# Performance work log

Measured on AMD Instinct MI355X. Metric: run time of the kernel, lower is better.

## Reference

```python
"""Hybrid diffusion / flow-matching backbone over latent tokens.

DEPTH layers, each: adaLN-modulated RMSNorm -> ONE combined input projection whose
columns are split among three parallel head groups (differential attention with 2-D
axial rotary | bidirectional HGRN2 gated linear recurrence | FNet 2-D Fourier mixing)
-> concatenation over head groups -> ONE output projection -> gated residual; then
adaLN-modulated RMSNorm -> gated ConvFFN -> gated residual. Context tokens form an
un-noised prefix processed by the same weights (modulated by c_ctx) and read only
context; latent tokens read context + latent.

Inputs:  x (BATCH, SEQ, D_MODEL), c (BATCH, D_MODEL), ctx (BATCH, CTX_LEN, D_MODEL),
         c_ctx (D_MODEL,), per-layer weights stacked over a leading DEPTH axis.
Output:  latent stream (BATCH, SEQ, D_MODEL) after the final RMSNorm.
"""
import math
import jax, jax.numpy as jnp
from jax import lax
import numpy as np

D_MODEL = 1024
BATCH = 8
SEQ = 2048
DEPTH = 2

GRID_W = 64
CTX_LEN = 256
N_HEADS_A = 4
DH_A = 64
DV_A = 2 * DH_A
WIDTH_A = N_HEADS_A * DV_A
N_HEADS_B = 4
DK_B = 64
DV_B = 64
WIDTH_BK = N_HEADS_B * DK_B
WIDTH_B = N_HEADS_B * DV_B
FN_GROUPS = 4
FN_GROUP_DIM = 64
WIDTH_C = FN_GROUPS * FN_GROUP_DIM
MIX_WIDTH = WIDTH_A + WIDTH_B + WIDTH_C
PROJ_SIZES = (WIDTH_A, WIDTH_A, WIDTH_A, WIDTH_BK, WIDTH_BK, WIDTH_BK, WIDTH_B, WIDTH_B, WIDTH_C)
PROJ_WIDTH = 3 * WIDTH_A + 3 * WIDTH_BK + 2 * WIDTH_B + WIDTH_C
D_FF = 2816
CONV_W = 3
Q_BLOCK = 128
CHUNK = 64
ROPE_BASE = 10000.0
EPS = 1e-6


def rms_norm(x, w):
    xf = x.astype(jnp.float32)
    y = xf * lax.rsqrt(jnp.mean(xf * xf, axis=-1, keepdims=True) + EPS)
    return (y * w.astype(jnp.float32)).astype(x.dtype)


def modulate(h, shift, scale):
    return h * (1 + scale) + shift


def flip(a):
    return jnp.flip(a, axis=1)


def axial_rope(rows):
    pos_r = jnp.repeat(jnp.arange(rows), GRID_W).astype(jnp.float32)
    pos_c = jnp.tile(jnp.arange(GRID_W), rows).astype(jnp.float32)
    half = DH_A // 2
    inv_freq = ROPE_BASE ** (-jnp.arange(0, half, 2, dtype=jnp.float32) / half)
    ang_r = pos_r[:, None] * inv_freq
    ang_c = pos_c[:, None] * inv_freq
    ang = jnp.concatenate([ang_r, ang_r, ang_c, ang_c], axis=-1)
    return jnp.cos(ang), jnp.sin(ang)


def _rotate_half(p):
    h = p.shape[-1] // 2
    return jnp.concatenate([-p[..., h:], p[..., :h]], axis=-1)


def apply_axial_rope(t, cos, sin):
    t_row, t_col = jnp.split(t, 2, axis=-1)
    rot = jnp.concatenate([_rotate_half(t_row), _rotate_half(t_col)], axis=-1)
    cos = cos[None, :, None, None, :]
    sin = sin[None, :, None, None, :]
    return (t * cos + rot * sin).astype(t.dtype)


def diff_attend(q, k, v, lam):
    s = jnp.einsum('bqhcd,bkhcd->bhcqk', q, k).astype(jnp.float32) * (DH_A ** -0.5)
    p = jax.nn.softmax(s, axis=-1)
    a = p[:, :, 0] - lam * p[:, :, 1]
    return jnp.einsum('bhqk,bkhd->bqhd', a, v.astype(jnp.float32))


def diff_attend_blocks(q, k, v, lam):
    b, l = q.shape[:2]
    nb = l // Q_BLOCK
    qb = q.reshape(b, nb, Q_BLOCK, N_HEADS_A, 2, DH_A).transpose(1, 0, 2, 3, 4, 5)
    o = lax.map(lambda blk: diff_attend(blk, k, v, lam), qb)
    return o.transpose(1, 0, 2, 3, 4).reshape(b, l, N_HEADS_A, DV_A)


def diff_head_norm(o, w, lam_init):
    b, l = o.shape[:2]
    return (rms_norm(o, w) * (1.0 - lam_init)).reshape(b, l, WIDTH_A)


def log_forget(z, lb):
    zf = z.astype(jnp.float32)
    return jnp.logaddexp(jnp.log(lb), jnp.log1p(-lb) + jax.nn.log_sigmoid(zf))


def hgrn_scan(q, k, v, logf, s0):
    b, l, h, _ = q.shape
    dv = v.shape[-1]
    nc = l // CHUNK

    def chunks(a):
        return a.reshape(b, nc, CHUNK, h, a.shape[-1]).transpose(1, 0, 3, 2, 4)

    lower = jnp.tril(jnp.ones((CHUNK, CHUNK), dtype=bool))[:, :, None]

    def step(state, blk):
        qc, kc, vc, gc = blk
        cum = jnp.cumsum(gc, axis=2)
        rel = jnp.where(lower, cum[:, :, :, None, :] - cum[:, :, None, :, :], -jnp.inf)
        scores = jnp.einsum('bhtd,bhsd,bhtsd->bhts', qc, kc, jnp.exp(rel))
        o = (jnp.einsum('bhts,bhsv->bhtv', scores, vc)
             + jnp.einsum('bhtd,bhdv->bhtv', qc * jnp.exp(cum), state))
        cum_end = cum[:, :, -1:, :]
        state = (jnp.exp(cum_end)[:, :, 0, :, None] * state
                 + jnp.einsum('bhsd,bhsv->bhdv', kc * jnp.exp(cum_end - cum), vc))
        return state, o

    state, o = lax.scan(step, s0, (chunks(q), chunks(k), chunks(v), chunks(logf)))
    return o.transpose(1, 0, 3, 2, 4).reshape(b, l, h, dv), state


def hgrn_final_state(k, v, logf):
    tail = flip(jnp.cumsum(flip(logf), axis=1)) - logf
    return jnp.einsum('blhk,blhv->bhkv', k * jnp.exp(tail), v)


def hgrn_bidir(m, s_fwd, s_bwd):
    o_f, st_f = hgrn_scan(m['qh'], m['kf'], m['vh'], m['gf'], s_fwd)
    o_b, st_b = hgrn_scan(flip(m['qh']), flip(m['kb']), flip(m['vh']), flip(m['gb']), s_bwd)
    return o_f + flip(o_b), st_f, st_b


def hgrn_out(o, og, w):
    b, l = o.shape[:2]
    return (rms_norm(o, w) * jax.nn.silu(og.astype(jnp.float32))).reshape(b, l, WIDTH_B)


def fourier_mix(u, w):
    b, l, _ = u.shape
    ug = u.astype(jnp.float32).reshape(b, l, FN_GROUPS, FN_GROUP_DIM)
    y = jnp.fft.fft2(ug, axes=(1, 3), norm='ortho').real.reshape(b, l, WIDTH_C)
    return y.astype(u.dtype) @ w


def conv_ffn(h, w_up, conv_w, conv_b, w_down):
    u = h @ w_up
    up = jnp.pad(u, ((0, 0), (1, 1), (0, 0)))
    u = up[:, :-2] * conv_w[0] + up[:, 1:-1] * conv_w[1] + up[:, 2:] * conv_w[2] + conv_b
    gate, val = jnp.split(u, 2, axis=-1)
    return (jax.nn.silu(gate) * val) @ w_down


def unpack(p, lb):
    b, l, _ = p.shape
    idx = np.cumsum(PROJ_SIZES)[:-1].tolist()
    qa, ka, va, qh, zf, zb, ih, gh, uf = jnp.split(p, idx, axis=-1)
    gf = log_forget(zf, lb[0]).reshape(b, l, N_HEADS_B, DK_B)
    gb = log_forget(zb, lb[1]).reshape(b, l, N_HEADS_B, DK_B)
    return {
        'qa': qa.reshape(b, l, N_HEADS_A, 2, DH_A),
        'ka': ka.reshape(b, l, N_HEADS_A, 2, DH_A),
        'va': va.reshape(b, l, N_HEADS_A, DV_A),
        'qh': qh.reshape(b, l, N_HEADS_B, DK_B).astype(jnp.float32),
        'gf': gf, 'gb': gb,
        'kf': -jnp.expm1(gf), 'kb': -jnp.expm1(gb),
        'vh': ih.reshape(b, l, N_HEADS_B, DV_B).astype(jnp.float32),
        'og': gh.reshape(b, l, N_HEADS_B, DV_B),
        'uf': uf,
    }


def merge(att, rec, four, w_out, dt):
    return jnp.concatenate([att.astype(dt), rec.astype(dt), four.astype(dt)], axis=-1) @ w_out


def setup_inputs(seed: int = 0) -> dict:
    key = jax.random.key(seed)
    ks = jax.random.split(key, 20)
    f32 = jnp.float32

    def nrm(k, shape, s):
        return s * jax.random.normal(k, shape, f32)

    return {
        'x': nrm(ks[0], (BATCH, SEQ, D_MODEL), 1.0),
        'c': nrm(ks[1], (BATCH, D_MODEL), 1.0),
        'ctx': nrm(ks[2], (BATCH, CTX_LEN, D_MODEL), 1.0),
        'c_ctx': nrm(ks[3], (D_MODEL,), 1.0),
        'w_ada': nrm(ks[4], (DEPTH, D_MODEL, 6 * D_MODEL), 0.5 * D_MODEL ** -0.5),
        'b_ada': nrm(ks[5], (DEPTH, 6 * D_MODEL), 0.02),
        'norm1_w': 1.0 + nrm(ks[6], (DEPTH, D_MODEL), 0.05),
        'norm2_w': 1.0 + nrm(ks[7], (DEPTH, D_MODEL), 0.05),
        'w_in': nrm(ks[8], (DEPTH, D_MODEL, PROJ_WIDTH), D_MODEL ** -0.5),
        'lam_qk': nrm(ks[9], (DEPTH, 4, DH_A), 0.1),
        'subln_w': 1.0 + nrm(ks[10], (DEPTH, DV_A), 0.05),
        'lb_param': nrm(ks[11], (DEPTH, 2, WIDTH_BK), 0.5),
        'hgrn_norm_w': 1.0 + nrm(ks[12], (DEPTH, DV_B), 0.05),
        'w_fnet': nrm(ks[13], (DEPTH, WIDTH_C, WIDTH_C), WIDTH_C ** -0.5),
        'w_out': nrm(ks[14], (DEPTH, MIX_WIDTH, D_MODEL), MIX_WIDTH ** -0.5),
        'w_up': nrm(ks[15], (DEPTH, D_MODEL, 2 * D_FF), D_MODEL ** -0.5),
        'conv_w': jnp.array([0.0, 1.0, 0.0], f32)[None, :, None] + nrm(ks[16], (DEPTH, CONV_W, 2 * D_FF), 0.2),
        'conv_b': nrm(ks[17], (DEPTH, 2 * D_FF), 0.02),
        'w_down': nrm(ks[18], (DEPTH, D_FF, D_MODEL), D_FF ** -0.5),
        'final_norm_w': 1.0 + nrm(ks[19], (D_MODEL,), 0.05),
    }


def reference(x, c, ctx, c_ctx, w_ada, b_ada, norm1_w, norm2_w, w_in, lam_qk, subln_w,
              lb_param, hgrn_norm_w, w_fnet, w_out, w_up, conv_w, conv_b, w_down, final_norm_w):
    b, l, _ = x.shape
    rows = l // GRID_W
    cos, sin = axial_rope(rows)
    lb_all = jnp.cumsum(jax.nn.softmax(lb_param.astype(jnp.float32), axis=0), axis=0)
    lb_all = lb_all - lb_all[0:1]
    c_act = jax.nn.silu(c)
    cc_act = jax.nn.silu(c_ctx)
    xc = ctx
    for li in range(DEPTH):
        last = li == DEPTH - 1
        dt = x.dtype
        mod = c_act @ w_ada[li] + b_ada[li]
        sh1, sc1, g1, sh2, sc2, g2 = jnp.split(mod[:, None, :], 6, axis=-1)
        mod_c = cc_act @ w_ada[li] + b_ada[li]
        sh1c, sc1c, g1c, sh2c, sc2c, g2c = jnp.split(mod_c[None, None, :], 6, axis=-1)
        lam_init = 0.8 - 0.6 * math.exp(-0.3 * li)
        lq1, lk1, lq2, lk2 = lam_qk[li].astype(jnp.float32)
        lam = jnp.exp(jnp.sum(lq1 * lk1)) - jnp.exp(jnp.sum(lq2 * lk2)) + lam_init

        m = unpack(modulate(rms_norm(x, norm1_w[li]), sh1, sc1) @ w_in[li], lb_all[li])
        mc = unpack(modulate(rms_norm(xc, norm1_w[li]), sh1c, sc1c) @ w_in[li], lb_all[li])

        k_all = jnp.concatenate([mc['ka'], apply_axial_rope(m['ka'], cos, sin)], axis=1)
        v_all = jnp.concatenate([mc['va'], m['va']], axis=1)
        att = diff_head_norm(diff_attend_blocks(apply_axial_rope(m['qa'], cos, sin), k_all, v_all, lam),
                             subln_w[li], lam_init)

        if last:
            s_f = hgrn_final_state(mc['kf'], mc['vh'], mc['gf'])
            s_b = hgrn_final_state(flip(mc['kb']), flip(mc['vh']), flip(mc['gb']))
        else:
            zeros = jnp.zeros((xc.shape[0], N_HEADS_B, DK_B, DV_B), jnp.float32)
            o_c, s_f, s_b = hgrn_bidir(mc, zeros, zeros)
        o_l, _, _ = hgrn_bidir(m, s_f, s_b)
        rec = hgrn_out(o_l, m['og'], hgrn_norm_w[li])

        four = fourier_mix(m['uf'], w_fnet[li])

        x = x + g1 * merge(att, rec, four, w_out[li], dt)
        x = x + g2 * conv_ffn(modulate(rms_norm(x, norm2_w[li]), sh2, sc2),
                              w_up[li], conv_w[li], conv_b[li], w_down[li])

        if not last:
            att_c = diff_head_norm(diff_attend(mc['qa'], mc['ka'], mc['va'], lam), subln_w[li], lam_init)
            rec_c = hgrn_out(o_c, mc['og'], hgrn_norm_w[li])
            four_c = fourier_mix(mc['uf'], w_fnet[li])
            xc = xc + g1c * merge(att_c, rec_c, four_c, w_out[li], dt)
            xc = xc + g2c * conv_ffn(modulate(rms_norm(xc, norm2_w[li]), sh2c, sc2c),
                                     w_up[li], conv_w[li], conv_b[li], w_down[li])
    return rms_norm(x, final_norm_w)
```

## Files before the change

kernel.hip:

```cpp
#include <hip/hip_runtime.h>
#include <hip/hip_cooperative_groups.h>
#include <cstdio>
#include <cstdint>
namespace pg8 {
#define PG8_LAS __attribute__((address_space(3)))
typedef unsigned short bf16_t;
typedef short bf16x8 __attribute__((ext_vector_type(8)));
typedef float f32x4 __attribute__((ext_vector_type(4)));
typedef unsigned u32x4 __attribute__((ext_vector_type(4)));
constexpr int BM = 256, BK = 64, HALF = 128, HTB = HALF * BK * 2  , STAGE_BYTES = 8 * HTB, NXCD = 8, WGM = 8;

__host__ __device__ __forceinline__ int lds_byte(int r, int c) { const int st = (r >> 4) * 2 + (c >> 5), rr = r & 15, cc = c & 31, ob = rr * 64 + cc * 2; return st * 1024 + (ob ^ (((ob >> 9) & 1) << 5)); }
__host__ __device__ __forceinline__ void stage_rc(int b, int& R, int& C) { const int st = b / 1024, sb = b % 1024, swz = sb ^ (((sb >> 9) & 1) << 5); R = (st >> 1) * 16 + swz / 64; C = (st & 1) * 32 + (swz % 64) / 2; }
__host__ __device__ __forceinline__ int perm32(int rho) { const int n = rho >> 4, i = rho & 15; return 8 * (i >> 2) + 4 * n + (i & 3); }

struct Unit { int pm, pn; };
struct Gemm { const bf16_t* A; const bf16_t* Bt; int M, N, K, pad; };

struct StaticOrder {
    int nM, nN, nwg, G, c;
    __host__ __device__ void init(int M, int N, int G_, int c_) { nM = M / BM; nN = N / BM; nwg = nM * nN; G = G_; c = c_; }
    __host__ __device__ bool next(int i, Unit& u) const {
        const long L = (long)i * G + c; if (L >= nwg) return false;
        int wgid = (int)L; { const int q = nwg / NXCD, r = nwg % NXCD, xcd = wgid % NXCD, off = wgid / NXCD; wgid = (xcd < r ? xcd * (q + 1) : r * (q + 1) + (xcd - r) * q) + off; }
        const int nig = WGM * nN, gid = wgid / nig, fm = gid * WGM, gsz = (nM - fm) < WGM ? (nM - fm) : WGM;
        u.pm = fm + ((wgid % nig) % gsz); u.pn = (wgid % nig) / gsz; return true;
    }
    __device__ __forceinline__ void a_ready(const Unit&) const {}
    __device__ __forceinline__ void done(const Unit&) const {}
};

template <class Epi, class Sched, bool ALIGN_EPI = false, bool SP2 = false>
__device__ __forceinline__ void gemm_phase(PG8_LAS unsigned char* lds, const Gemm g, const Sched& S, const Epi& E) {
    const int tid = threadIdx.x, wid = __builtin_amdgcn_readfirstlane(tid >> 6), lane = tid & 63, wr = wid >> 2, wc = wid & 3, fr = lane & 15, fq = lane >> 4;
    const int K = g.K, nt = K / BK;
    unsigned voffA[2], voffB[2];
#pragma unroll
    for (int i = 0; i < 2; ++i) { int R, C; stage_rc(tid * 16 + i * 8192, R, C); const int Rb = Epi::PERM ? ((R & ~31) + perm32(R & 31)) : R;
        voffA[i] = (unsigned)(R * K + C) * 2u; voffB[i] = (unsigned)(Rb * K + C) * 2u; }
    const size_t kstep = (size_t)(BK * 2);
    const size_t hstep = (size_t)HALF * K * 2;
    const size_t tstep = 2 * hstep;
    const unsigned ldsw = (unsigned)wid * 1024u;
    const int aoff = lds_byte(wr * 64 + fr, fq * 8), boff = lds_byte(wc * 32 + fr, fq * 8);
#define PG8_SA(b, h) (((b) * 2 + (h)) * HTB)
#define PG8_SB(b, h) ((4 + (b) * 2 + (h)) * HTB)
#define PG8_STAGE(bufoff, gbase, voff) do { _Pragma("unroll") for (int _i = 0; _i < 2; ++_i) \
        __builtin_amdgcn_global_load_lds((const unsigned*)((const char*)(gbase) + (voff)[_i]), (PG8_LAS unsigned*)(lds + (bufoff) + ldsw + _i * 8192), 16, 0, 0); } while (0)
#define PG8_LDA(dst, b, h) do { _Pragma("unroll") for (int m = 0; m < 4; ++m) _Pragma("unroll") for (int k = 0; k < 2; ++k) dst[m][k] = *(const PG8_LAS bf16x8*)(lds + PG8_SA(b, h) + aoff + m * 2048 + k * 1024); } while (0)
#define PG8_LDB(dst, b, h) do { _Pragma("unroll") for (int n = 0; n < 2; ++n) _Pragma("unroll") for (int k = 0; k < 2; ++k) dst[n][k] = *(const PG8_LAS bf16x8*)(lds + PG8_SB(b, h) + boff + n * 2048 + k * 1024); } while (0)
#define PG8_MMA(ai, bj, At, Bt) do { __builtin_amdgcn_s_setprio(1); _Pragma("unroll") for (int m = 0; m < 4; ++m) _Pragma("unroll") for (int n = 0; n < 2; ++n) _Pragma("unroll") for (int k = 0; k < 2; ++k) \
        acc[ai][bj][m][n] = __builtin_amdgcn_mfma_f32_16x16x32_bf16(Bt[n][k], At[m][k], acc[ai][bj][m][n], 0, 0, 0); __builtin_amdgcn_s_setprio(0); } while (0)
#define PG8_WAIT_V(n) asm volatile("s_waitcnt vmcnt(" #n ")" ::: "memory")
#define PG8_WAIT_L(n) asm volatile("s_waitcnt lgkmcnt(" #n ")" ::: "memory")
#define PG8_BAR __builtin_amdgcn_s_barrier()
#define PG8_SCHED __builtin_amdgcn_sched_barrier(0)
    Unit cur, nxt; int ui = 0;
    if (!S.next(0, cur)) return;
    f32x4 acc[2][2][4][2];
#pragma unroll
    for (int a = 0; a < 2; ++a)
#pragma unroll
        for (int b = 0; b < 2; ++b)
#pragma unroll
            for (int m = 0; m < 4; ++m)
#pragma unroll
                for (int n = 0; n < 2; ++n) acc[a][b][m][n] = (f32x4){0.f, 0.f, 0.f, 0.f};
    bf16x8 At[4][2], B0[2][2], B1[2][2];
    const char* cA = (const char*)g.A + (size_t)cur.pm * tstep; const char* cB = (const char*)g.Bt + (size_t)cur.pn * tstep;
    S.a_ready(cur);
    if constexpr (SP2) {
        PG8_STAGE(PG8_SB(0, 0), cB, voffB); PG8_STAGE(PG8_SB(0, 1), cB + hstep, voffB); PG8_STAGE(PG8_SA(0, 0), cA, voffA); PG8_STAGE(PG8_SA(0, 1), cA + hstep, voffA);
        if (wr == 1) PG8_BAR;
        PG8_WAIT_V(2); PG8_BAR;
        PG8_STAGE(PG8_SB(1, 0), cB + kstep, voffB); PG8_STAGE(PG8_SA(1, 0), cA + kstep, voffA); PG8_STAGE(PG8_SB(1, 1), cB + hstep + kstep, voffB);
        PG8_WAIT_V(6); PG8_BAR;
    } else {
        PG8_STAGE(PG8_SB(0, 0), cB, voffB); PG8_STAGE(PG8_SA(0, 0), cA, voffA); PG8_STAGE(PG8_SB(0, 1), cB + hstep, voffB); PG8_STAGE(PG8_SA(0, 1), cA + hstep, voffA);
        if (wr == 1) PG8_BAR;
        PG8_WAIT_V(4); PG8_BAR;
        PG8_STAGE(PG8_SB(1, 0), cB + kstep, voffB); PG8_STAGE(PG8_SA(1, 0), cA + kstep, voffA); PG8_STAGE(PG8_SB(1, 1), cB + hstep + kstep, voffB);
        PG8_WAIT_V(6); PG8_BAR;
    }
    for (;;) {
        const bool has_next = S.next(ui + 1, nxt);
        const char* nA = has_next ? (const char*)g.A + (size_t)nxt.pm * tstep : cA; const char* nB = has_next ? (const char*)g.Bt + (size_t)nxt.pn * tstep : cB;
        for (int t = 0; t < nt; t += 2) {
            const bool last = (t == nt - 2);
            const char* a1 = cA + (size_t)(t + 1) * kstep;
            const char* a2 = last ? nA : cA + (size_t)(t + 2) * kstep; const char* b2 = last ? nB : cB + (size_t)(t + 2) * kstep;
            const char* a3 = a2 + kstep; const char* b3 = b2 + kstep;
            if (last && has_next) S.a_ready(nxt);
            if constexpr (SP2) {
            PG8_LDB(B0, 0, 0); PG8_LDB(B1, 0, 1); PG8_SCHED; PG8_LDA(At, 0, 0); PG8_STAGE(PG8_SA(1, 1), a1 + hstep, voffA);
            PG8_WAIT_V(8); PG8_WAIT_L(0); PG8_BAR; PG8_MMA(0, 0, At, B0); PG8_MMA(0, 1, At, B1); PG8_BAR; PG8_SCHED;
            PG8_LDA(At, 0, 1); PG8_STAGE(PG8_SB(0, 0), b2, voffB); PG8_STAGE(PG8_SB(0, 1), b2 + hstep, voffB); PG8_STAGE(PG8_SA(0, 0), a2, voffA);
            PG8_WAIT_V(8); PG8_WAIT_L(0); PG8_BAR; PG8_MMA(1, 0, At, B0); PG8_MMA(1, 1, At, B1); PG8_BAR; PG8_SCHED;
            PG8_LDB(B0, 1, 0); PG8_LDB(B1, 1, 1); PG8_SCHED; PG8_LDA(At, 1, 0); PG8_STAGE(PG8_SA(0, 1), a2 + hstep, voffA);
            PG8_WAIT_V(8); PG8_WAIT_L(0); PG8_BAR; PG8_MMA(0, 0, At, B0); PG8_MMA(0, 1, At, B1); PG8_BAR; PG8_SCHED;
            PG8_LDA(At, 1, 1); PG8_STAGE(PG8_SB(1, 0), b3, voffB); PG8_STAGE(PG8_SB(1, 1), b3 + hstep, voffB); PG8_STAGE(PG8_SA(1, 0), a3, voffA);
            PG8_WAIT_V(8); PG8_WAIT_L(0); PG8_BAR; PG8_MMA(1, 0, At, B0); PG8_MMA(1, 1, At, B1); PG8_BAR; PG8_SCHED;
            } else {
            PG8_LDB(B0, 0, 0); PG8_SCHED; PG8_LDA(At, 0, 0); PG8_STAGE(PG8_SA(1, 1), a1 + hstep, voffA);
            PG8_WAIT_L(8); PG8_BAR; PG8_WAIT_L(0); PG8_MMA(0, 0, At, B0); PG8_BAR; PG8_SCHED;
            PG8_LDB(B1, 0, 1); PG8_STAGE(PG8_SB(0, 0), b2, voffB);
            PG8_BAR; PG8_WAIT_L(0); PG8_MMA(0, 1, At, B1); PG8_BAR;
            PG8_LDA(At, 0, 1); PG8_STAGE(PG8_SA(0, 0), a2, voffA);
            PG8_BAR; PG8_WAIT_L(0); PG8_MMA(1, 0, At, B0); PG8_BAR; PG8_SCHED;
            PG8_STAGE(PG8_SB(0, 1), b2 + hstep, voffB);
            PG8_WAIT_V(6); PG8_BAR; PG8_MMA(1, 1, At, B1); PG8_BAR;
            PG8_LDB(B0, 1, 0); PG8_SCHED; PG8_LDA(At, 1, 0); PG8_STAGE(PG8_SA(0, 1), a2 + hstep, voffA);
            PG8_WAIT_L(8); PG8_BAR; PG8_WAIT_L(0); PG8_MMA(0, 0, At, B0); PG8_BAR; PG8_SCHED;
            PG8_LDB(B1, 1, 1); PG8_STAGE(PG8_SB(1, 0), b3, voffB);
            PG8_BAR; PG8_WAIT_L(0); PG8_MMA(0, 1, At, B1); PG8_BAR;
            PG8_LDA(At, 1, 1); PG8_STAGE(PG8_SA(1, 0), a3, voffA);
            PG8_BAR; PG8_WAIT_L(0); PG8_MMA(1, 0, At, B0); PG8_BAR; PG8_SCHED;
            PG8_STAGE(PG8_SB(1, 1), b3 + hstep, voffB);
            PG8_WAIT_V(6); PG8_BAR; PG8_MMA(1, 1, At, B1); PG8_BAR;
            }
        }
        if constexpr (ALIGN_EPI) { if (wr == 0) PG8_BAR; }
        if constexpr (!Epi::AFTER_DRAIN) { E(acc, cur, wr, wc, fr, fq); S.done(cur); }
        if (!has_next) break;
#pragma unroll
        for (int a = 0; a < 2; ++a)
#pragma unroll
            for (int b = 0; b < 2; ++b)
#pragma unroll
                for (int m = 0; m < 4; ++m)
#pragma unroll
                    for (int n = 0; n < 2; ++n) acc[a][b][m][n] = (f32x4){0.f, 0.f, 0.f, 0.f};
        cur = nxt; cA = nA; cB = nB; ++ui;
        if constexpr (ALIGN_EPI) { if (wr == 1) PG8_BAR; }
    }
    PG8_WAIT_V(0);
    if constexpr (!ALIGN_EPI) { if (wr == 0) PG8_BAR; }
    PG8_BAR;
    if constexpr (Epi::AFTER_DRAIN) { E.fused(acc, cur, wr, wc, fr, fq, lds, wid, lane); S.done(cur); }
#undef PG8_SA
#undef PG8_SB
#undef PG8_STAGE
#undef PG8_LDA
#undef PG8_LDB
#undef PG8_MMA
#undef PG8_WAIT_V
#undef PG8_WAIT_L
#undef PG8_BAR
#undef PG8_SCHED
}
}

using pg8::bf16_t; using pg8::bf16x8; using pg8::f32x4;
typedef float f32x16 __attribute__((ext_vector_type(16)));
typedef short s16x4 __attribute__((ext_vector_type(4)));
typedef unsigned u32x4 __attribute__((ext_vector_type(4)));
typedef unsigned u32x2 __attribute__((ext_vector_type(2)));
#define LAS __attribute__((address_space(3)))

constexpr int DM = 1024, NB = 8, SEQ = 2048, CTX = 256, MLAT = NB * SEQ, MCTX = NB * CTX, MTOT = MLAT + MCTX;
constexpr int PW = 3072, DFF = 2816, KEYS = SEQ + CTX, NCH = 36  ;
constexpr float EPS = 1e-6f;
constexpr float QSCALE = 0.125f * 1.4426950408889634f;

constexpr size_t MiB = 1u << 20;
constexpr size_t WS_CTL = 0;
constexpr size_t WS_MOD = 64 * 1024;
constexpr size_t WS_LAM = 512 * 1024;
constexpr size_t WS_LB = WS_LAM + 256;
constexpr size_t WS_ROPE = WS_LB + 4096;
constexpr size_t WS_STATS = 1 * MiB;
constexpr size_t WS_WIN = 4 * MiB;
constexpr size_t WS_WOUT = 16 * MiB;
constexpr size_t WS_WUP = 21 * MiB;
constexpr size_t WS_WDOWN = 32 * MiB;
constexpr size_t WS_DFT = 38 * MiB;
constexpr size_t WS_DFTC = 46 * MiB;
constexpr size_t WS_CTXX = 47 * MiB;
constexpr size_t WS_H = 55 * MiB;
constexpr size_t WS_QA = 91 * MiB;
constexpr size_t WS_KC = 109 * MiB;
constexpr size_t WS_VT = 127 * MiB;
constexpr size_t WS_QH = 145 * MiB;
constexpr size_t WS_VH = 154 * MiB;
constexpr size_t WS_OG = 163 * MiB;
constexpr size_t WS_UU = 172 * MiB;
constexpr size_t WS_GF = 181 * MiB;
constexpr size_t WS_GB = 199 * MiB;
constexpr size_t WS_L = 217 * MiB;
constexpr size_t WS_DC = 235 * MiB;
constexpr size_t WS_BT = 236 * MiB;
constexpr size_t WS_BTC = 244 * MiB;
constexpr size_t WS_FOLD = 245 * MiB;
constexpr size_t WS_G = 91 * MiB;
constexpr size_t WS_UCH = 190 * MiB;
constexpr size_t WS_END = 248 * MiB;

__device__ __forceinline__ bf16_t f2bf(float f) { unsigned u = __float_as_uint(f); return (bf16_t)((u + 0x7fffu + ((u >> 16) & 1u)) >> 16); }
__device__ __forceinline__ float bf2f(bf16_t h) { return __uint_as_float(((unsigned)h) << 16); }
__device__ __forceinline__ unsigned pk2(float lo, float hi) { return (unsigned)f2bf(lo) | ((unsigned)f2bf(hi) << 16); }
__device__ __forceinline__ float silu_f(float v) { return v / (1.f + __expf(-v)); }
__device__ __forceinline__ float wave_sum(float v) {
#pragma unroll
    for (int o = 1; o < 64; o <<= 1) v += __shfl_xor(v, o);
    return v;
}

__global__ void k_small(const float* lam_qk, const float* lb_param, float* lam_out, float* lb_out, float* rope) {
    const int tid = threadIdx.x;
    if (tid < 2) {
        const float* p = lam_qk + tid * 256; float s1 = 0.f, s2 = 0.f;
        for (int i = 0; i < 64; ++i) { s1 += p[i] * p[64 + i]; s2 += p[128 + i] * p[192 + i]; }
        const float lam_init = 0.8f - 0.6f * expf(-0.3f * (float)tid);
        lam_out[tid] = expf(s1) - expf(s2) + lam_init; lam_out[2 + tid] = 1.f - lam_init;
    }
    for (int i = tid; i < 512; i += blockDim.x) {
        const float p0 = lb_param[i], p1 = lb_param[512 + i];
        lb_out[i] = 0.f; lb_out[512 + i] = 1.f / (1.f + expf(p0 - p1));
    }
    for (int i = tid; i < 1024; i += blockDim.x) {
        const int pos = i >> 4, j = i & 15;
        const double f = pow(10000.0, -(double)j / 16.0), a = (double)pos * f;
        rope[i] = (float)cos(a); rope[1024 + i] = (float)sin(a);
    }
}
__global__ void __launch_bounds__(512) k_adaln(const float* c, const float* cctx, const float* w_ada, const float* b_ada, float* mod) {
    __shared__ float cs[9][1024]; __shared__ float red[8][9][64];
    const int tid = threadIdx.x, li = blockIdx.x / 96, nb = blockIdx.x % 96, n = nb * 64 + (tid & 63), ks = tid >> 6;
    for (int i = tid; i < 9 * 1024; i += 512) { const int r = i >> 10, k = i & 1023; const float v = r < 8 ? c[r * 1024 + k] : cctx[k]; cs[r][k] = silu_f(v); }
    __syncthreads();
    float acc[9];
#pragma unroll
    for (int r = 0; r < 9; ++r) acc[r] = 0.f;
    const float* W = w_ada + (size_t)li * 1024 * 6144 + n;
    for (int k = ks * 128; k < ks * 128 + 128; ++k) { const float w = W[(size_t)k * 6144];
#pragma unroll
        for (int r = 0; r < 9; ++r) acc[r] += cs[r][k] * w; }
#pragma unroll
    for (int r = 0; r < 9; ++r) red[ks][r][tid & 63] = acc[r];
    __syncthreads();
    for (int i = tid; i < 9 * 64; i += 512) { const int r = i >> 6, nn = i & 63; float s = b_ada[li * 6144 + nb * 64 + nn];
        for (int q = 0; q < 8; ++q) s += red[q][r][nn];
        mod[((size_t)li * 9 + r) * 6144 + nb * 64 + nn] = s; }
}
__global__ void __launch_bounds__(256) k_fold(const float* w_fnet, const float* w_out, float* F) {
    const int li = blockIdx.z, i = blockIdx.y, n = blockIdx.x * 256 + threadIdx.x;
    __shared__ float wf[256];
    wf[threadIdx.x] = w_fnet[((size_t)li * 256 + i) * 256 + threadIdx.x];
    __syncthreads();
    const float* wo = w_out + ((size_t)li * 1024 + 768) * 1024 + n; float s = 0.f;
    for (int j = 0; j < 256; ++j) s += wf[j] * wo[(size_t)j * 1024];
    F[((size_t)li * 256 + i) * 1024 + n] = s;
}
__global__ void __launch_bounds__(256) k_transpose(const float* W, const float* W2, bf16_t* WT, int ksplit, int K, int N, int upperm) {
    __shared__ float t[32][33];
    const int n0 = blockIdx.x * 32, k0 = blockIdx.y * 32, tx = threadIdx.x & 31, ty = threadIdx.x >> 5;
    for (int i = ty; i < 32; i += 8) {
        const int np = n0 + tx; int col = np;
        if (upperm) { const int tile = np >> 8, w = np & 255; col = w < 128 ? tile * 128 + w : DFF + tile * 128 + (w - 128); }
        const int k = k0 + i;
        t[i][tx] = (k < ksplit) ? W[(size_t)k * N + col] : W2[(size_t)(k - ksplit) * N + col];
    }
    __syncthreads();
    for (int i = ty; i < 32; i += 8) WT[(size_t)(n0 + i) * K + k0 + tx] = f2bf(t[tx][i]);
}
__global__ void k_dftgen(bf16_t* A, int L) {
    const int idx = blockIdx.x * blockDim.x + threadIdx.x; if (idx >= L * L) return;
    const int lp = idx / L, kk = idx % L, h = L / 2; const int k = kk <= h ? kk : kk - h;
    const int ph = (int)(((long)k * lp) % L);
    float s, c; sincospif(2.0f * (float)ph / (float)L, &s, &c);
    const float sc = rsqrtf((float)L);
    A[idx] = f2bf(kk <= h ? c * sc : -s * sc);
}
__global__ void __launch_bounds__(512) k_normmod(const float* xlat, const float* xctx, const float* w, const float* mod, bf16_t* H, int shoff, int nrows) {
    const int lane = threadIdx.x & 63, row = blockIdx.x * 8 + (threadIdx.x >> 6); if (row >= nrows) return;
    const float* src = row < MLAT ? xlat + (size_t)row * DM : xctx + (size_t)(row - MLAT) * DM;
    const float* mv = mod + (size_t)(row < MLAT ? (row >> 11) : 8) * 6144 + shoff;
    f32x4 v[4]; float ss = 0.f;
#pragma unroll
    for (int j = 0; j < 4; ++j) { v[j] = *(const f32x4*)(src + (lane + 64 * j) * 4); ss += v[j][0] * v[j][0] + v[j][1] * v[j][1] + v[j][2] * v[j][2] + v[j][3] * v[j][3]; }
    const float rstd = rsqrtf(wave_sum(ss) * (1.f / DM) + EPS);
#pragma unroll
    for (int j = 0; j < 4; ++j) { const int c = (lane + 64 * j) * 4;
        const f32x4 wv = *(const f32x4*)(w + c), sh = *(const f32x4*)(mv + c), sc = *(const f32x4*)(mv + 1024 + c);
        float o[4];
#pragma unroll
        for (int e = 0; e < 4; ++e) o[e] = (v[j][e] * rstd * wv[e]) * (1.f + sc[e]) + sh[e];
        u32x2 pk; pk.x = pk2(o[0], o[1]); pk.y = pk2(o[2], o[3]);
        *(u32x2*)(H + (size_t)row * DM + c) = pk; }
}
__global__ void __launch_bounds__(512) k_finalnorm(float* x, const float* w, int nrows) {
    const int lane = threadIdx.x & 63, row = blockIdx.x * 8 + (threadIdx.x >> 6); if (row >= nrows) return;
    float* src = x + (size_t)row * DM;
    f32x4 v[4]; float ss = 0.f;
#pragma unroll
    for (int j = 0; j < 4; ++j) { v[j] = *(const f32x4*)(src + (lane + 64 * j) * 4); ss += v[j][0] * v[j][0] + v[j][1] * v[j][1] + v[j][2] * v[j][2] + v[j][3] * v[j][3]; }
    const float rstd = rsqrtf(wave_sum(ss) * (1.f / DM) + EPS);
#pragma unroll
    for (int j = 0; j < 4; ++j) { const int c = (lane + 64 * j) * 4; const f32x4 wv = *(const f32x4*)(w + c);
        f32x4 o; for (int e = 0; e < 4; ++e) o[e] = v[j][e] * rstd * wv[e];
        *(f32x4*)(src + c) = o; }
}

template <class F> __device__ __forceinline__ void epi_for_each(const f32x4 (&acc)[2][2][4][2], const pg8::Unit& u, int wr, int wc, int fr, int fq, F f) {
#pragma unroll
    for (int ai = 0; ai < 2; ++ai)
#pragma unroll
        for (int m = 0; m < 4; ++m) { const int row = u.pm * 256 + ai * 128 + wr * 64 + m * 16 + fr;
#pragma unroll
            for (int bj = 0; bj < 2; ++bj) { const int col = u.pn * 256 + bj * 128 + wc * 32 + fq * 8;
                float v[8];
#pragma unroll
                for (int e = 0; e < 4; ++e) { v[e] = acc[ai][bj][m][0][e]; v[4 + e] = acc[ai][bj][m][1][e]; }
                f(row, col, v); } }
}
__device__ __forceinline__ void store8_bf16(bf16_t* p, const float* v) { u32x4 w; w.x = pk2(v[0], v[1]); w.y = pk2(v[2], v[3]); w.z = pk2(v[4], v[5]); w.w = pk2(v[6], v[7]); *(u32x4*)p = w; }

struct EpiStoreBf16 {
    static constexpr bool PERM = true, AFTER_DRAIN = false;
    bf16_t* O; int ldc, pad;
    __device__ __forceinline__ void operator()(const f32x4 (&acc)[2][2][4][2], const pg8::Unit& u, int wr, int wc, int fr, int fq) const {
        epi_for_each(acc, u, wr, wc, fr, fq, [&](int row, int col, float* v) __attribute__((always_inline)) { store8_bf16(O + (size_t)row * ldc + col, v); });
    }
};
struct EpiDft {
    static constexpr bool PERM = true, AFTER_DRAIN = false;
    bf16_t* MIX; int rowbase, L;
    __device__ __forceinline__ void operator()(const f32x4 (&acc)[2][2][4][2], const pg8::Unit& u, int wr, int wc, int fr, int fq) const {
        epi_for_each(acc, u, wr, wc, fr, fq, [&](int row, int col, float* v) __attribute__((always_inline)) { const int b = col >> 8, ch = col & 255; store8_bf16(MIX + (size_t)(rowbase + b * L + row) * DM + 768 + ch, v); });
    }
};
struct EpiResid {
    static constexpr bool PERM = true, AFTER_DRAIN = false;
    const float* xin_lat; const float* xin_ctx; float* xout_lat; float* xout_ctx; const float* mod; int goff, pad;
    __device__ __forceinline__ void operator()(const f32x4 (&acc)[2][2][4][2], const pg8::Unit& u, int wr, int wc, int fr, int fq) const {
        const bool ctx = u.pm >= 64; const float* gv = mod + (size_t)(ctx ? 8 : (u.pm >> 3)) * 6144 + goff;
        const float* xi = ctx ? xin_ctx - (size_t)MLAT * DM : xin_lat; float* xo = ctx ? xout_ctx - (size_t)MLAT * DM : xout_lat;
        epi_for_each(acc, u, wr, wc, fr, fq, [&](int row, int col, float* v) __attribute__((always_inline)) {
            const size_t off = (size_t)row * DM + col; const f32x4 g0 = *(const f32x4*)(gv + col), g1 = *(const f32x4*)(gv + col + 4);
            const f32x4 x0 = *(const f32x4*)(xi + off), x1 = *(const f32x4*)(xi + off + 4); f32x4 o0, o1;
            for (int e = 0; e < 4; ++e) { o0[e] = x0[e] + g0[e] * v[e]; o1[e] = x1[e] + g1[e] * v[4 + e]; }
            *(f32x4*)(xo + off) = o0; *(f32x4*)(xo + off + 4) = o1; });
    }
};
__device__ __forceinline__ float log_forget(float z, float lb) {
    const float e = __expf(-fabsf(z)), r = __builtin_amdgcn_rcpf(1.f + e);
    if (lb <= 0.f) { const float l1p = e < 0.01f ? e * (1.f - e * (0.5f - e * 0.33333333f)) : __logf(1.f + e); return fminf(z, 0.f) - l1p; }
    const float k = (1.f - lb) * (z >= 0.f ? e * r : r);
    return k < 0.01f ? -k * (1.f + k * (0.5f + k * 0.33333333f)) : __logf(1.f - k);
}
struct EpiInProj {
    static constexpr bool PERM = true, AFTER_DRAIN = false;
    bf16_t *QA, *KC, *VT, *QH, *VH, *OG, *UU; float *GF, *GB; const float* rope; const float* lb;
    __device__ __forceinline__ void operator()(const f32x4 (&acc)[2][2][4][2], const pg8::Unit& u, int wr, int wc, int fr, int fq) const {
        const int pn = u.pn; const bool ctx = u.pm >= 64;
        if (pn < 4) {
            epi_for_each(acc, u, wr, wc, fr, fq, [&](int row, int col, float* v) __attribute__((always_inline)) {
                int b, t; if (ctx) { const int rc = row - MLAT; b = rc >> 8; t = rc & 255; } else { b = row >> 11; t = row & 2047; }
                if (!ctx) {
                    const int cl = col & 63, gi = cl >> 5, i0 = cl & 31, j0 = i0 & 15; const bool second = i0 >= 16;
                    const int pos = gi ? (t & 63) : (t >> 6);
                    const float* ct = rope + pos * 16 + j0; const f32x4 c0 = *(const f32x4*)ct, c1 = *(const f32x4*)(ct + 4), s0 = *(const f32x4*)(ct + 1024), s1 = *(const f32x4*)(ct + 1028);
#pragma unroll
                    for (int e = 0; e < 8; ++e) { const float pr = __shfl_xor(v[e], 32); const float cs = e < 4 ? c0[e & 3] : c1[e & 3], sn = e < 4 ? s0[e & 3] : s1[e & 3]; v[e] = second ? v[e] * cs + pr * sn : v[e] * cs - pr * sn; }
                }
                if (pn < 2) {
#pragma unroll
                    for (int e = 0; e < 8; ++e) v[e] *= QSCALE;
                    store8_bf16(QA + (size_t)row * 512 + col, v);
                } else store8_bf16(KC + (size_t)(b * KEYS + (ctx ? t : CTX + t)) * 512 + (col - 512), v);
                asm volatile("" ::: "memory"); });
        } else if (pn < 6) {
            epi_for_each(acc, u, wr, wc, fr, fq, [&](int row, int col, float* v) __attribute__((always_inline)) {
                int b, t; if (ctx) { const int rc = row - MLAT; b = rc >> 8; t = rc & 255; } else { b = row >> 11; t = row & 2047; }
                const int cc = col - 1024, hh = cc >> 7, dv = cc & 127, key = ctx ? t : CTX + t;
                bf16_t* p = VT + ((size_t)((b * 4 + hh) * 128 + dv)) * KEYS + key;
#pragma unroll
                for (int e = 0; e < 8; ++e) p[(size_t)e * KEYS] = f2bf(v[e]);
                asm volatile("" ::: "memory"); });
        } else if (pn == 7 || pn == 8) {
            const float* lbp0 = lb + (pn == 7 ? 0 : 256) - (pn == 7 ? 1792 : 2048); float* G0 = (pn == 7 ? GF : GB) - (pn == 7 ? 1792 : 2048);
            epi_for_each(acc, u, wr, wc, fr, fq, [&](int row, int col, float* v) __attribute__((always_inline)) {
                const float* lbp = lbp0 + col; float* G = G0 + (size_t)row * 256 + col;
                (void)lbp; f32x4 o0, o1;
#pragma unroll
                for (int e = 0; e < 4; ++e) { o0[e] = v[e]; o1[e] = v[4 + e]; }
                *(f32x4*)G = o0; *(f32x4*)(G + 4) = o1;
                asm volatile("" ::: "memory"); });
        } else {
            bf16_t* dst = pn == 6 ? QH : pn == 9 ? VH : pn == 10 ? OG : UU; const int c0 = pn * 256; const bool act = pn == 10;
            epi_for_each(acc, u, wr, wc, fr, fq, [&](int row, int col, float* v) __attribute__((always_inline)) {
                if (act) {
#pragma unroll
                    for (int e = 0; e < 8; ++e) v[e] = silu_f(v[e]);
                }
                store8_bf16(dst + (size_t)row * 256 + (col - c0), v);
                asm volatile("" ::: "memory"); });
        }
    }
};

template <class Epi> __global__ void __launch_bounds__(512, 2) k_gemm(pg8::Gemm g, Epi E) {
    extern __shared__ __attribute__((aligned(16))) unsigned char lds[];
    pg8::StaticOrder S; S.init(g.M, g.N, (int)gridDim.x, (int)blockIdx.x);
    pg8::gemm_phase<Epi, pg8::StaticOrder, true, true>((LAS unsigned char*)lds, g, S, E);
}

constexpr int KS_STRIDE = 272, VS_STRIDE = 136;
struct AttnArgs { const bf16_t* QA; const bf16_t* KC; const bf16_t* VT; float* STATS; bf16_t* MIX; const float* lamp; const float* subw; int nlat, nunits; };
template <int PASS> __device__ __forceinline__ void attn_unit(unsigned char* lds, const AttnArgs& A, int unit) {
    const int tid = threadIdx.x, lane = tid & 63, wid = tid >> 6, r32 = lane & 31, hi = lane >> 5;
    int b, h, qrow0, nkeys;
    if (unit < A.nlat) { b = unit >> 5; h = (unit >> 3) & 3; qrow0 = b * SEQ + (unit & 7) * 256; nkeys = KEYS; }
    else { const int uc = unit - A.nlat; b = uc >> 2; h = uc & 3; qrow0 = MLAT + b * CTX; nkeys = CTX; }
    unsigned char* Ks = lds; unsigned char* Vs = lds + 64 * KS_STRIDE;
    const int qrow = qrow0 + wid * 32 + r32;
    bf16x8 qf[2][4];
    { const bf16_t* qp = A.QA + (size_t)qrow * 512 + h * 128 + hi * 8;
#pragma unroll
      for (int c = 0; c < 2; ++c)
#pragma unroll
          for (int s = 0; s < 4; ++s) qf[c][s] = *(const bf16x8*)(qp + c * 64 + s * 16); }
    const float lam = A.lamp[0];
    float m0 = -1e30f, m1 = -1e30f, l0 = 0.f, l1 = 0.f, nM0 = 0.f, nM1 = 0.f;
    f32x16 O[4];
    if (PASS == 2) { nM0 = -A.STATS[(size_t)qrow * 8 + h * 2]; nM1 = -A.STATS[(size_t)qrow * 8 + h * 2 + 1];
#pragma unroll
        for (int d = 0; d < 4; ++d)
#pragma unroll
            for (int r = 0; r < 16; ++r) O[d][r] = 0.f; }
    const bf16_t* kbase = A.KC + (size_t)b * KEYS * 512 + h * 128;
    const bf16_t* vbase = A.VT + (size_t)((b * 4 + h) * 128) * KEYS;
    for (int t0 = 0; t0 < nkeys; t0 += 64) {
        __syncthreads();
#pragma unroll
        for (int i = 0; i < 2; ++i) { const int idx = tid + 512 * i, row = idx >> 4, ch = idx & 15;
            *(u32x4*)(Ks + row * KS_STRIDE + ch * 16) = *(const u32x4*)(kbase + (size_t)(t0 + row) * 512 + ch * 8); }
        if (PASS == 2) {
#pragma unroll
            for (int i = 0; i < 2; ++i) { const int idx = tid + 512 * i, row = idx >> 3, ch = idx & 7;
                const u32x4 w = *(const u32x4*)(vbase + (size_t)row * KEYS + t0 + ch * 8);
                u32x2 a, c2; a.x = w.x; a.y = w.y; c2.x = w.z; c2.y = w.w;
                *(u32x2*)(Vs + row * VS_STRIDE + ch * 16) = a; *(u32x2*)(Vs + row * VS_STRIDE + ch * 16 + 8) = c2; }
        }
        __syncthreads();
#pragma unroll
        for (int kb = 0; kb < 2; ++kb) {
            f32x16 S0, S1;
#pragma unroll
            for (int r = 0; r < 16; ++r) { S0[r] = nM0; S1[r] = nM1; }
            const unsigned char* kp = Ks + (kb * 32 + r32) * KS_STRIDE + hi * 16;
#pragma unroll
            for (int s = 0; s < 4; ++s) {
                const bf16x8 k0 = *(const bf16x8*)(kp + s * 32), k1 = *(const bf16x8*)(kp + 128 + s * 32);
                S0 = __builtin_amdgcn_mfma_f32_32x32x16_bf16(k0, qf[0][s], S0, 0, 0, 0);
                S1 = __builtin_amdgcn_mfma_f32_32x32x16_bf16(k1, qf[1][s], S1, 0, 0, 0);
            }
            if (PASS == 1) {
                float x0 = S0[0], x1 = S1[0];
#pragma unroll
                for (int r = 1; r < 16; ++r) { x0 = fmaxf(x0, S0[r]); x1 = fmaxf(x1, S1[r]); }
                x0 = fmaxf(x0, __shfl_xor(x0, 32)); x1 = fmaxf(x1, __shfl_xor(x1, 32));
                const float n0 = fmaxf(m0, x0), n1 = fmaxf(m1, x1);
                float a0 = 0.f, a1 = 0.f;
#pragma unroll
                for (int r = 0; r < 16; ++r) { a0 += __builtin_amdgcn_exp2f(S0[r] - n0); a1 += __builtin_amdgcn_exp2f(S1[r] - n1); }
                l0 = l0 * __builtin_amdgcn_exp2f(m0 - n0) + a0; l1 = l1 * __builtin_amdgcn_exp2f(m1 - n1) + a1; m0 = n0; m1 = n1;
            } else {
                bf16x8 pa[2];
#pragma unroll
                for (int sp = 0; sp < 2; ++sp) { float a[8];
#pragma unroll
                    for (int j = 0; j < 8; ++j) a[j] = __builtin_amdgcn_exp2f(S0[8 * sp + j]) - lam * __builtin_amdgcn_exp2f(S1[8 * sp + j]);
                    u32x4 w; w.x = pk2(a[0], a[1]); w.y = pk2(a[2], a[3]); w.z = pk2(a[4], a[5]); w.w = pk2(a[6], a[7]);
                    pa[sp] = __builtin_bit_cast(bf16x8, w); }
#pragma unroll
                for (int d = 0; d < 4; ++d)
#pragma unroll
                    for (int sp = 0; sp < 2; ++sp) {
                        const unsigned char* vp = Vs + (d * 32 + r32) * VS_STRIDE + (kb * 32 + 16 * sp + 4 * hi) * 2;
                        const s16x4 lo = *(const s16x4*)vp, hh = *(const s16x4*)(vp + 16);
                        const bf16x8 vf = (bf16x8){lo[0], lo[1], lo[2], lo[3], hh[0], hh[1], hh[2], hh[3]};
                        O[d] = __builtin_amdgcn_mfma_f32_32x32x16_bf16(vf, pa[sp], O[d], 0, 0, 0);
                    }
            }
        }
    }
    if (PASS == 1) {
        l0 += __shfl_xor(l0, 32); l1 += __shfl_xor(l1, 32);
        if (hi == 0) { A.STATS[(size_t)qrow * 8 + h * 2] = m0 + __log2f(l0); A.STATS[(size_t)qrow * 8 + h * 2 + 1] = m1 + __log2f(l1); }
    } else {
        float ss = 0.f;
#pragma unroll
        for (int d = 0; d < 4; ++d)
#pragma unroll
            for (int r = 0; r < 16; ++r) ss += O[d][r] * O[d][r];
        ss += __shfl_xor(ss, 32);
        const float sc = rsqrtf(ss * (1.f / 128.f) + EPS) * A.lamp[2];
        bf16_t* op = A.MIX + (size_t)qrow * DM + h * 128;
#pragma unroll
        for (int d = 0; d < 4; ++d)
#pragma unroll
            for (int g = 0; g < 4; ++g) { const int dv = d * 32 + 8 * g + 4 * hi; const f32x4 w = *(const f32x4*)(A.subw + dv);
                u32x2 pk; pk.x = pk2(O[d][4 * g] * sc * w[0], O[d][4 * g + 1] * sc * w[1]); pk.y = pk2(O[d][4 * g + 2] * sc * w[2], O[d][4 * g + 3] * sc * w[3]);
                *(u32x2*)(op + dv) = pk; }
    }
}
template <int PASS> __global__ void __launch_bounds__(512, 2) k_attn(AttnArgs A) {
    __shared__ __attribute__((aligned(16))) unsigned char lds[64 * KS_STRIDE + 128 * VS_STRIDE];
    for (int u = blockIdx.x; u < A.nunits; u += gridDim.x) attn_unit<PASS>(lds, A, u);
}

constexpr int LS = 72;
__device__ __forceinline__ int hg_row(int b, int dir, int cs, int i) {
    int p = cs * 64 + i;
    if (p < CTX) return MLAT + b * CTX + (dir ? CTX - 1 - p : p);
    p -= CTX; return b * SEQ + (dir ? SEQ - 1 - p : p);
}
__device__ __forceinline__ f32x4 mm_tile(const bf16_t* A, const bf16_t* Bt, int tm, int tn, int lane, f32x4 acc) {
    const int r = lane & 15, q = lane >> 4;
#pragma unroll
    for (int ks = 0; ks < 2; ++ks) {
        const bf16x8 a = *(const bf16x8*)(A + (tm * 16 + r) * LS + ks * 32 + q * 8), b = *(const bf16x8*)(Bt + (tn * 16 + r) * LS + ks * 32 + q * 8);
        acc = __builtin_amdgcn_mfma_f32_16x16x32_bf16(a, b, acc, 0, 0, 0);
    }
    return acc;
}
struct HgArgs { const bf16_t* QH; const bf16_t* VH; const bf16_t* OG; const float* GF; const float* GB; bf16_t* L; float* DC; bf16_t* MIX; const float* wn; const float* lb; int nunits, pad; };
__global__ void __launch_bounds__(512) k_hgrn_h1(HgArgs A) {
    __shared__ __attribute__((aligned(16))) bf16_t K2t[64 * LS]; __shared__ __attribute__((aligned(16))) bf16_t Vt[64 * LS]; __shared__ float part[8][64];
    const int tid = threadIdx.x, lane = tid & 63, wid = tid >> 6, d = tid & 63, p8 = tid >> 6;
    for (int unit = blockIdx.x; unit < A.nunits; unit += gridDim.x) {
        const int seq = unit / NCH, cs = unit % NCH, dir = seq & 1, bh = seq >> 1, b = bh >> 2, h = bh & 3;
        const float* G = dir ? A.GB : A.GF; const float lbv = A.lb[dir * 256 + h * 64 + d];
        float g[8], c[8]; int rows[8];
#pragma unroll
        for (int e = 0; e < 8; ++e) { rows[e] = hg_row(b, dir, cs, 8 * p8 + e); g[e] = log_forget(G[(size_t)rows[e] * 256 + h * 64 + d], lbv); }
        c[0] = g[0];
#pragma unroll
        for (int e = 1; e < 8; ++e) c[e] = c[e - 1] + g[e];
        __syncthreads();
        part[p8][d] = c[7];
        __syncthreads();
        float off = 0.f, tot = 0.f;
#pragma unroll
        for (int p = 0; p < 8; ++p) { const float x = part[p][d]; tot += x; if (p < p8) off += x; }
#pragma unroll
        for (int e = 0; e < 8; ++e) { const float cc = c[e] + off; const float k = -expm1f(g[e]); K2t[d * LS + 8 * p8 + e] = f2bf(k * __expf(tot - cc)); }
#pragma unroll
        for (int e = 0; e < 8; ++e) Vt[d * LS + 8 * p8 + e] = A.VH[(size_t)rows[e] * 256 + h * 64 + d];
        if (p8 == 0) A.DC[(size_t)unit * 64 + d] = __expf(tot);
        __syncthreads();
        const int tm = wid >> 1; bf16_t* Lp = A.L + (size_t)unit * 4096;
#pragma unroll
        for (int j = 0; j < 2; ++j) { const int tn = 2 * (wid & 1) + j; f32x4 acc = {0.f, 0.f, 0.f, 0.f};
            acc = mm_tile(Vt, K2t, tm, tn, lane, acc);
#pragma unroll
            for (int r = 0; r < 4; ++r) Lp[(tm * 16 + 4 * (lane >> 4) + r) * 64 + tn * 16 + (lane & 15)] = f2bf(acc[r]); }
    }
}
__global__ void __launch_bounds__(256) k_hgrn_scan(bf16_t* L, const float* DC) {
    const int idx = blockIdx.x * 256 + threadIdx.x, seq = idx >> 12, e = idx & 4095, d = e & 63;
    float S = 0.f;
    for (int cs = 0; cs < NCH; ++cs) { const size_t o = ((size_t)seq * NCH + cs) * 4096 + e; const float lv = bf2f(L[o]); L[o] = f2bf(S); S = DC[((size_t)seq * NCH + cs) * 64 + d] * S + lv; }
}
__global__ void __launch_bounds__(512) k_hgrn_h3(HgArgs A, int nlat) {
    __shared__ __attribute__((aligned(16))) bf16_t Q1[64 * LS]; __shared__ __attribute__((aligned(16))) bf16_t K1[64 * LS]; __shared__ __attribute__((aligned(16))) bf16_t Q2[64 * LS];
    __shared__ __attribute__((aligned(16))) bf16_t Vt[64 * LS]; __shared__ __attribute__((aligned(16))) bf16_t St[64 * LS]; __shared__ __attribute__((aligned(16))) bf16_t Sm[64 * LS];
    __shared__ float part[8][64]; __shared__ float Ol[64][65];
    const int tid = threadIdx.x, lane = tid & 63, wid = tid >> 6, d = tid & 63, p8 = tid >> 6;
    for (int unit = blockIdx.x; unit < A.nunits; unit += gridDim.x) {
        int b, h, J; bool ctx;
        if (unit < nlat) { ctx = false; b = unit >> 7; h = (unit >> 5) & 3; J = unit & 31; } else { const int uc = unit - nlat; ctx = true; b = uc >> 4; h = (uc >> 2) & 3; J = uc & 3; }
        for (int dir = 0; dir < 2; ++dir) {
            const int cs = ctx ? (dir ? 3 - J : J) : (dir ? 4 + 31 - J : 4 + J);
            const int seq = (b * 4 + h) * 2 + dir; const float* G = dir ? A.GB : A.GF; const float lbv = A.lb[dir * 256 + h * 64 + d];
            float g[8], c[8]; int rows[8];
#pragma unroll
            for (int e = 0; e < 8; ++e) { rows[e] = hg_row(b, dir, cs, 8 * p8 + e); g[e] = log_forget(G[(size_t)rows[e] * 256 + h * 64 + d], lbv); }
            c[0] = g[0];
#pragma unroll
            for (int e = 1; e < 8; ++e) c[e] = c[e - 1] + g[e];
            __syncthreads();
            part[p8][d] = c[7];
            __syncthreads();
            float off = 0.f, R = 0.f;
#pragma unroll
            for (int p = 0; p < 8; ++p) { const float x = part[p][d]; if (p < 4) R += x; if (p < p8) off += x; }
            const bf16_t* Sp = A.L + ((size_t)seq * NCH + cs) * 4096;
#pragma unroll
            for (int e = 0; e < 8; ++e) { const int i = 8 * p8 + e; const float cc = c[e] + off, k = -expm1f(g[e]), q = bf2f(A.QH[(size_t)rows[e] * 256 + h * 64 + d]);
                Q1[i * LS + d] = f2bf(q * __expf(cc - R)); K1[i * LS + d] = f2bf(k * __expf(R - cc)); Q2[i * LS + d] = f2bf(q * __expf(cc));
                Vt[d * LS + i] = A.VH[(size_t)rows[e] * 256 + h * 64 + d];
                St[i * LS + d] = Sp[i * 64 + d]; }
            __syncthreads();
            const int tm = wid >> 1, q4 = lane >> 4, r16 = lane & 15;
#pragma unroll
            for (int j = 0; j < 2; ++j) { const int tn = 2 * (wid & 1) + j; f32x4 acc = {0.f, 0.f, 0.f, 0.f};
                acc = mm_tile(Q1, K1, tm, tn, lane, acc);
#pragma unroll
                for (int r = 0; r < 4; ++r) { const int t = tm * 16 + 4 * q4 + r, s = tn * 16 + r16; Sm[t * LS + s] = f2bf(s <= t ? acc[r] : 0.f); } }
            __syncthreads();
#pragma unroll
            for (int j = 0; j < 2; ++j) { const int tn = 2 * (wid & 1) + j; f32x4 acc = {0.f, 0.f, 0.f, 0.f};
                acc = mm_tile(Sm, Vt, tm, tn, lane, acc);
                acc = mm_tile(Q2, St, tm, tn, lane, acc);
#pragma unroll
                for (int r = 0; r < 4; ++r) { const int t = tm * 16 + 4 * q4 + r, v = tn * 16 + r16;
                    if (dir == 0) Ol[t][v] = acc[r]; else Ol[63 - t][v] += acc[r]; } }
            __syncthreads();
        }
        {
            const int tk = tid >> 3, v0 = (tid & 7) * 8; const int row = ctx ? MLAT + b * CTX + J * 64 + tk : b * SEQ + J * 64 + tk;
            float o[8], ss = 0.f;
#pragma unroll
            for (int e = 0; e < 8; ++e) { o[e] = Ol[tk][v0 + e]; ss += o[e] * o[e]; }
            ss += __shfl_xor(ss, 1); ss += __shfl_xor(ss, 2); ss += __shfl_xor(ss, 4);
            const float rstd = rsqrtf(ss * (1.f / 64.f) + EPS);
            const u32x4 ogw = *(const u32x4*)(A.OG + (size_t)row * 256 + h * 64 + v0);
            const unsigned og[4] = {ogw.x, ogw.y, ogw.z, ogw.w};
#pragma unroll
            for (int e = 0; e < 8; ++e) { const float gt = __uint_as_float((e & 1) ? (og[e >> 1] & 0xffff0000u) : (og[e >> 1] << 16)); o[e] = o[e] * rstd * A.wn[v0 + e] * gt; }
            store8_bf16(A.MIX + (size_t)row * DM + 512 + h * 64 + v0, o);
        }
    }
}

__global__ void __launch_bounds__(512) k_dftprep(const bf16_t* UU, int rowbase, int L, bf16_t* Bt) {
    __shared__ float F[32][256]; __shared__ float T[2][64];
    const int tid = threadIdx.x, ntile = L / 32, b = blockIdx.x / ntile, k0 = (blockIdx.x % ntile) * 32, hL = L / 2;
    if (tid < 64) { float s, c; sincospif((float)tid / 32.f, &s, &c); T[0][tid] = c * 0.125f; T[1][tid] = s * 0.125f; }
    for (int i = tid; i < 32 * 256; i += 512) { const int r = i >> 8, ch = i & 255, kk = k0 + r; const int k = kk <= hL ? kk : kk - hL;
        const float a = bf2f(UU[(size_t)(rowbase + b * L + k) * 256 + ch]);
        float f;
        if (k == 0 || k == hL) f = a; else { const float bb = bf2f(UU[(size_t)(rowbase + b * L + L - k) * 256 + ch]); f = kk <= hL ? a + bb : a - bb; }
        F[r][ch] = f; }
    __syncthreads();
    const int ch = tid >> 1, half = tid & 1, g = ch >> 6, cp = ch & 63;
    float o[16];
#pragma unroll
    for (int i = 0; i < 16; ++i) o[i] = 0.f;
    for (int c = 0; c < 64; ++c) { const int ph = (c * cp) & 63; const float tc = T[0][ph], ts = T[1][ph];
#pragma unroll
        for (int i = 0; i < 16; ++i) { const int r = 16 * half + i; o[i] += F[r][g * 64 + c] * ((k0 + r) <= hL ? tc : ts); } }
    bf16_t* op = Bt + (size_t)(b * 256 + ch) * L + k0 + 16 * half;
    store8_bf16(op, o); store8_bf16(op + 8, o + 8);
}

__global__ void __launch_bounds__(256) k_convgate(const bf16_t* U, int nrows, int seqlen, const float* conv_w, const float* conv_b, bf16_t* G, int grow0) {
    const int idx = blockIdx.x * 256 + threadIdx.x; const int r = idx / 352, j0 = (idx % 352) * 8; if (r >= nrows) return;
    const int t = r % seqlen; const bool hp = t > 0, hn = t < seqlen - 1;
    const int cg = (j0 >> 7) * 256 + (j0 & 127), cv = cg + 128;
    float og[8];
    const bf16_t* up = U + (size_t)r * 5632;
    u32x4 z; z.x = z.y = z.z = z.w = 0u;
    const u32x4 g1 = *(const u32x4*)(up + cg), v1 = *(const u32x4*)(up + cv);
    const u32x4 g0 = hp ? *(const u32x4*)(up - 5632 + cg) : z, v0 = hp ? *(const u32x4*)(up - 5632 + cv) : z;
    const u32x4 g2 = hn ? *(const u32x4*)(up + 5632 + cg) : z, v2 = hn ? *(const u32x4*)(up + 5632 + cv) : z;
    const unsigned G0[4] = {g0.x, g0.y, g0.z, g0.w}, G1[4] = {g1.x, g1.y, g1.z, g1.w}, G2[4] = {g2.x, g2.y, g2.z, g2.w};
    const unsigned V0[4] = {v0.x, v0.y, v0.z, v0.w}, V1[4] = {v1.x, v1.y, v1.z, v1.w}, V2[4] = {v2.x, v2.y, v2.z, v2.w};
#pragma unroll
    for (int e = 0; e < 8; ++e) {
        const int jg = j0 + e, jv = DFF + j0 + e;
#define UNPK(W) __uint_as_float((e & 1) ? (W[e >> 1] & 0xffff0000u) : (W[e >> 1] << 16))
        const float a = conv_w[jg] * UNPK(G0) + conv_w[2 * DFF + jg] * UNPK(G1) + conv_w[4 * DFF + jg] * UNPK(G2) + conv_b[jg];
        const float c = conv_w[jv] * UNPK(V0) + conv_w[2 * DFF + jv] * UNPK(V1) + conv_w[4 * DFF + jv] * UNPK(V2) + conv_b[jv];
#undef UNPK
        og[e] = silu_f(a) * c;
    }
    store8_bf16(G + (size_t)(grow0 + r) * DFF + j0, og);
}

#define LAUNCH_CHECK(what) do { hipError_t e_ = hipPeekAtLastError(); if (e_ != hipSuccess) fprintf(stderr, "kernel_launch: %s failed: %s\n", what, hipGetErrorName(e_)); } while (0)
template <class Epi> static void launch_gemm(const pg8::Gemm& g, const Epi& E, hipStream_t stream) {
    static bool attr = false;
    if (!attr) { (void)hipFuncSetAttribute((const void*)k_gemm<Epi>, hipFuncAttributeMaxDynamicSharedMemorySize, pg8::STAGE_BYTES); attr = true; }
    const int units = (g.M / 256) * (g.N / 256); const int grid = units < 256 ? units : 256;
    hipLaunchKernelGGL(k_gemm<Epi>, dim3(grid), dim3(512), pg8::STAGE_BYTES, stream, g, E);
    LAUNCH_CHECK("gemm");
}

extern "C" void kernel_launch(void* const* d_in, const int* in_sizes, int n_in, void* d_out, int out_size, void* d_ws, size_t ws_size, hipStream_t stream) {
    if (n_in != 20 || ws_size < WS_END || out_size != MLAT * DM) { fprintf(stderr, "kernel_launch: unexpected sizes (n_in %d, ws %zu, out %d)\n", n_in, ws_size, out_size); return; }
    const float* x = (const float*)d_in[0]; const float* c = (const float*)d_in[1]; const float* ctx = (const float*)d_in[2]; const float* c_ctx = (const float*)d_in[3];
    const float* w_ada = (const float*)d_in[4]; const float* b_ada = (const float*)d_in[5]; const float* norm1_w = (const float*)d_in[6]; const float* norm2_w = (const float*)d_in[7];
    const float* w_in = (const float*)d_in[8]; const float* lam_qk = (const float*)d_in[9]; const float* subln_w = (const float*)d_in[10]; const float* lb_param = (const float*)d_in[11];
    const float* hgrn_norm_w = (const float*)d_in[12]; const float* w_fnet = (const float*)d_in[13]; const float* w_out = (const float*)d_in[14]; const float* w_up = (const float*)d_in[15];
    const float* conv_w = (const float*)d_in[16]; const float* conv_b = (const float*)d_in[17]; const float* w_down = (const float*)d_in[18]; const float* final_norm_w = (const float*)d_in[19];
    unsigned char* ws = (unsigned char*)d_ws; float* out = (float*)d_out;
    float* MOD = (float*)(ws + WS_MOD); float* LAM = (float*)(ws + WS_LAM); float* LB = (float*)(ws + WS_LB); float* ROPE = (float*)(ws + WS_ROPE); float* STATS = (float*)(ws + WS_STATS);
    bf16_t* WIN = (bf16_t*)(ws + WS_WIN); bf16_t* WOUT = (bf16_t*)(ws + WS_WOUT); bf16_t* WUP = (bf16_t*)(ws + WS_WUP); bf16_t* WDOWN = (bf16_t*)(ws + WS_WDOWN);
    bf16_t* DFT = (bf16_t*)(ws + WS_DFT); bf16_t* DFTC = (bf16_t*)(ws + WS_DFTC); float* CTXX = (float*)(ws + WS_CTXX); bf16_t* H = (bf16_t*)(ws + WS_H); bf16_t* MIX = H;
    bf16_t* QA = (bf16_t*)(ws + WS_QA); bf16_t* KC = (bf16_t*)(ws + WS_KC); bf16_t* VT = (bf16_t*)(ws + WS_VT); bf16_t* QH = (bf16_t*)(ws + WS_QH); bf16_t* VH = (bf16_t*)(ws + WS_VH);
    bf16_t* OG = (bf16_t*)(ws + WS_OG); bf16_t* UU = (bf16_t*)(ws + WS_UU); float* GF = (float*)(ws + WS_GF); float* GB = (float*)(ws + WS_GB);
    bf16_t* LBUF = (bf16_t*)(ws + WS_L); float* DC = (float*)(ws + WS_DC); bf16_t* BT = (bf16_t*)(ws + WS_BT); bf16_t* BTC = (bf16_t*)(ws + WS_BTC); float* FOLD = (float*)(ws + WS_FOLD);
    bf16_t* GBUF = (bf16_t*)(ws + WS_G); bf16_t* UCH = (bf16_t*)(ws + WS_UCH);

    hipLaunchKernelGGL(k_small, dim3(1), dim3(256), 0, stream, lam_qk, lb_param, LAM, LB, ROPE);
    hipLaunchKernelGGL(k_adaln, dim3(192), dim3(512), 0, stream, c, c_ctx, w_ada, b_ada, MOD);
    hipLaunchKernelGGL(k_fold, dim3(4, 256, 2), dim3(256), 0, stream, w_fnet, w_out, FOLD);
    for (int li = 0; li < 2; ++li) {
        hipLaunchKernelGGL(k_transpose, dim3(PW / 32, DM / 32), dim3(256), 0, stream, w_in + (size_t)li * DM * PW, (const float*)nullptr, WIN + (size_t)li * PW * DM, DM, DM, PW, 0);
        hipLaunchKernelGGL(k_transpose, dim3(DM / 32, DM / 32), dim3(256), 0, stream, w_out + (size_t)li * DM * DM, (const float*)(FOLD + (size_t)li * 256 * DM), WOUT + (size_t)li * DM * DM, 768, DM, DM, 0);
    }
    hipLaunchKernelGGL(k_dftgen, dim3(SEQ * SEQ / 256), dim3(256), 0, stream, DFT, SEQ);
    hipLaunchKernelGGL(k_dftgen, dim3(CTX * CTX / 256), dim3(256), 0, stream, DFTC, CTX);
    LAUNCH_CHECK("prologue");

    for (int li = 0; li < 2; ++li) {
        const bool last = li == 1; const float* mod = MOD + (size_t)li * 9 * 6144;
        const float* xl = li == 0 ? x : out; const float* xc = li == 0 ? ctx : CTXX;
        hipLaunchKernelGGL(k_transpose, dim3(2 * DFF / 32, DM / 32), dim3(256), 0, stream, w_up + (size_t)li * DM * 2 * DFF, (const float*)nullptr, WUP, DM, DM, 2 * DFF, 1);
        hipLaunchKernelGGL(k_transpose, dim3(DM / 32, DFF / 32), dim3(256), 0, stream, w_down + (size_t)li * DFF * DM, (const float*)nullptr, WDOWN, DFF, DFF, DM, 0);
        hipLaunchKernelGGL(k_normmod, dim3(MTOT / 8), dim3(512), 0, stream, xl, xc, norm1_w + li * DM, mod, H, 0, MTOT);
        { pg8::Gemm g{H, WIN + (size_t)li * PW * DM, MTOT, PW, DM}; EpiInProj E{QA, KC, VT, QH, VH, OG, UU, GF, GB, ROPE, LB + li * 512}; launch_gemm(g, E, stream); }
        { AttnArgs A{QA, KC, VT, STATS, MIX, LAM + li, subln_w + li * 128, 256, last ? 256 : 288};
          hipLaunchKernelGGL(k_attn<1>, dim3(A.nunits), dim3(512), 0, stream, A);
          hipLaunchKernelGGL(k_attn<2>, dim3(A.nunits), dim3(512), 0, stream, A); LAUNCH_CHECK("attn"); }
        { HgArgs A{QH, VH, OG, GF, GB, LBUF, DC, MIX, hgrn_norm_w + li * 64, LB + li * 512, 64 * NCH};
          hipLaunchKernelGGL(k_hgrn_h1, dim3(1024), dim3(512), 0, stream, A);
          hipLaunchKernelGGL(k_hgrn_scan, dim3(64 * 4096 / 256), dim3(256), 0, stream, LBUF, (const float*)DC);
          A.nunits = last ? 1024 : 1024 + 128;
          hipLaunchKernelGGL(k_hgrn_h3, dim3(A.nunits), dim3(512), 0, stream, A, 1024); LAUNCH_CHECK("hgrn"); }
        hipLaunchKernelGGL(k_dftprep, dim3(NB * SEQ / 32), dim3(512), 0, stream, (const bf16_t*)UU, 0, SEQ, BT);
        { pg8::Gemm g{DFT, BT, SEQ, NB * 256, SEQ}; EpiDft E{MIX, 0, SEQ}; launch_gemm(g, E, stream); }
        if (!last) {
            hipLaunchKernelGGL(k_dftprep, dim3(NB * CTX / 32), dim3(512), 0, stream, (const bf16_t*)UU, MLAT, CTX, BTC);
            pg8::Gemm g{DFTC, BTC, CTX, NB * 256, CTX}; EpiDft E{MIX, MLAT, CTX}; launch_gemm(g, E, stream);
        }
        const int Mff = last ? MLAT : MTOT;
        { pg8::Gemm g{MIX, WOUT + (size_t)li * DM * DM, Mff, DM, DM}; EpiResid E{xl, xc, out, CTXX, mod, 2048}; launch_gemm(g, E, stream); }
        hipLaunchKernelGGL(k_normmod, dim3(Mff / 8), dim3(512), 0, stream, (const float*)out, (const float*)CTXX, norm2_w + li * DM, mod, H, 3072, Mff);
        for (int r0 = 0; r0 < Mff; r0 += 4096) {
            const int nr = (Mff - r0) < 4096 ? (Mff - r0) : 4096;
            pg8::Gemm g{H + (size_t)r0 * DM, WUP, nr, 2 * DFF, DM}; EpiStoreBf16 E{UCH, 2 * DFF}; launch_gemm(g, E, stream);
            hipLaunchKernelGGL(k_convgate, dim3(nr * 352 / 256), dim3(256), 0, stream, (const bf16_t*)UCH, nr, r0 < MLAT ? SEQ : CTX, conv_w + (size_t)li * 3 * 2 * DFF, conv_b + (size_t)li * 2 * DFF, GBUF, r0);
        }
        { pg8::Gemm g{GBUF, WDOWN, Mff, DM, DFF}; EpiResid E{out, CTXX, out, CTXX, mod, 5120}; launch_gemm(g, E, stream); }
        LAUNCH_CHECK("layer");
    }
    hipLaunchKernelGGL(k_finalnorm, dim3(MLAT / 8), dim3(512), 0, stream, out, final_norm_w, MLAT);
    LAUNCH_CHECK("final");
}
```

Before: 2.724 ms.

## Fuse whole forward pass into one cooperative persistent megakernel with grid syncs

Result: slower. 3.757 ms (+37.9%).

```diff
diff --git a/kernel.hip b/kernel.hip
--- a/kernel.hip
+++ b/kernel.hip
@@ -2,6 +2,7 @@
 #include <hip/hip_cooperative_groups.h>
 #include <cstdio>
 #include <cstdint>
+__device__ __forceinline__ int tid_opaque() { int t = threadIdx.x; asm volatile("" : "+v"(t)); return t; }
 namespace pg8 {
 #define PG8_LAS __attribute__((address_space(3)))
 typedef unsigned short bf16_t;
@@ -32,7 +33,7 @@
 
 template <class Epi, class Sched, bool ALIGN_EPI = false, bool SP2 = false>
 __device__ __forceinline__ void gemm_phase(PG8_LAS unsigned char* lds, const Gemm g, const Sched& S, const Epi& E) {
-    const int tid = threadIdx.x, wid = __builtin_amdgcn_readfirstlane(tid >> 6), lane = tid & 63, wr = wid >> 2, wc = wid & 3, fr = lane & 15, fq = lane >> 4;
+    const int tid = tid_opaque(), wid = __builtin_amdgcn_readfirstlane(tid >> 6), lane = tid & 63, wr = wid >> 2, wc = wid & 3, fr = lane & 15, fq = lane >> 4;
     const int K = g.K, nt = K / BK;
     unsigned voffA[2], voffB[2];
 #pragma unroll
@@ -205,102 +206,6 @@
     return v;
 }
 
-__global__ void k_small(const float* lam_qk, const float* lb_param, float* lam_out, float* lb_out, float* rope) {
-    const int tid = threadIdx.x;
-    if (tid < 2) {
-        const float* p = lam_qk + tid * 256; float s1 = 0.f, s2 = 0.f;
-        for (int i = 0; i < 64; ++i) { s1 += p[i] * p[64 + i]; s2 += p[128 + i] * p[192 + i]; }
-        const float lam_init = 0.8f - 0.6f * expf(-0.3f * (float)tid);
-        lam_out[tid] = expf(s1) - expf(s2) + lam_init; lam_out[2 + tid] = 1.f - lam_init;
-    }
-    for (int i = tid; i < 512; i += blockDim.x) {
-        const float p0 = lb_param[i], p1 = lb_param[512 + i];
-        lb_out[i] = 0.f; lb_out[512 + i] = 1.f / (1.f + expf(p0 - p1));
-    }
-    for (int i = tid; i < 1024; i += blockDim.x) {
-        const int pos = i >> 4, j = i & 15;
-        const double f = pow(10000.0, -(double)j / 16.0), a = (double)pos * f;
-        rope[i] = (float)cos(a); rope[1024 + i] = (float)sin(a);
-    }
-}
-__global__ void __launch_bounds__(512) k_adaln(const float* c, const float* cctx, const float* w_ada, const float* b_ada, float* mod) {
-    __shared__ float cs[9][1024]; __shared__ float red[8][9][64];
-    const int tid = threadIdx.x, li = blockIdx.x / 96, nb = blockIdx.x % 96, n = nb * 64 + (tid & 63), ks = tid >> 6;
-    for (int i = tid; i < 9 * 1024; i += 512) { const int r = i >> 10, k = i & 1023; const float v = r < 8 ? c[r * 1024 + k] : cctx[k]; cs[r][k] = silu_f(v); }
-    __syncthreads();
-    float acc[9];
-#pragma unroll
-    for (int r = 0; r < 9; ++r) acc[r] = 0.f;
-    const float* W = w_ada + (size_t)li * 1024 * 6144 + n;
-    for (int k = ks * 128; k < ks * 128 + 128; ++k) { const float w = W[(size_t)k * 6144];
-#pragma unroll
-        for (int r = 0; r < 9; ++r) acc[r] += cs[r][k] * w; }
-#pragma unroll
-    for (int r = 0; r < 9; ++r) red[ks][r][tid & 63] = acc[r];
-    __syncthreads();
-    for (int i = tid; i < 9 * 64; i += 512) { const int r = i >> 6, nn = i & 63; float s = b_ada[li * 6144 + nb * 64 + nn];
-        for (int q = 0; q < 8; ++q) s += red[q][r][nn];
-        mod[((size_t)li * 9 + r) * 6144 + nb * 64 + nn] = s; }
-}
-__global__ void __launch_bounds__(256) k_fold(const float* w_fnet, const float* w_out, float* F) {
-    const int li = blockIdx.z, i = blockIdx.y, n = blockIdx.x * 256 + threadIdx.x;
-    __shared__ float wf[256];
-    wf[threadIdx.x] = w_fnet[((size_t)li * 256 + i) * 256 + threadIdx.x];
-    __syncthreads();
-    const float* wo = w_out + ((size_t)li * 1024 + 768) * 1024 + n; float s = 0.f;
-    for (int j = 0; j < 256; ++j) s += wf[j] * wo[(size_t)j * 1024];
-    F[((size_t)li * 256 + i) * 1024 + n] = s;
-}
-__global__ void __launch_bounds__(256) k_transpose(const float* W, const float* W2, bf16_t* WT, int ksplit, int K, int N, int upperm) {
-    __shared__ float t[32][33];
-    const int n0 = blockIdx.x * 32, k0 = blockIdx.y * 32, tx = threadIdx.x & 31, ty = threadIdx.x >> 5;
-    for (int i = ty; i < 32; i += 8) {
-        const int np = n0 + tx; int col = np;
-        if (upperm) { const int tile = np >> 8, w = np & 255; col = w < 128 ? tile * 128 + w : DFF + tile * 128 + (w - 128); }
-        const int k = k0 + i;
-        t[i][tx] = (k < ksplit) ? W[(size_t)k * N + col] : W2[(size_t)(k - ksplit) * N + col];
-    }
-    __syncthreads();
-    for (int i = ty; i < 32; i += 8) WT[(size_t)(n0 + i) * K + k0 + tx] = f2bf(t[tx][i]);
-}
-__global__ void k_dftgen(bf16_t* A, int L) {
-    const int idx = blockIdx.x * blockDim.x + threadIdx.x; if (idx >= L * L) return;
-    const int lp = idx / L, kk = idx % L, h = L / 2; const int k = kk <= h ? kk : kk - h;
-    const int ph = (int)(((long)k * lp) % L);
-    float s, c; sincospif(2.0f * (float)ph / (float)L, &s, &c);
-    const float sc = rsqrtf((float)L);
-    A[idx] = f2bf(kk <= h ? c * sc : -s * sc);
-}
-__global__ void __launch_bounds__(512) k_normmod(const float* xlat, const float* xctx, const float* w, const float* mod, bf16_t* H, int shoff, int nrows) {
-    const int lane = threadIdx.x & 63, row = blockIdx.x * 8 + (threadIdx.x >> 6); if (row >= nrows) return;
-    const float* src = row < MLAT ? xlat + (size_t)row * DM : xctx + (size_t)(row - MLAT) * DM;
-    const float* mv = mod + (size_t)(row < MLAT ? (row >> 11) : 8) * 6144 + shoff;
-    f32x4 v[4]; float ss = 0.f;
-#pragma unroll
-    for (int j = 0; j < 4; ++j) { v[j] = *(const f32x4*)(src + (lane + 64 * j) * 4); ss += v[j][0] * v[j][0] + v[j][1] * v[j][1] + v[j][2] * v[j][2] + v[j][3] * v[j][3]; }
-    const float rstd = rsqrtf(wave_sum(ss) * (1.f / DM) + EPS);
-#pragma unroll
-    for (int j = 0; j < 4; ++j) { const int c = (lane + 64 * j) * 4;
-        const f32x4 wv = *(const f32x4*)(w + c), sh = *(const f32x4*)(mv + c), sc = *(const f32x4*)(mv + 1024 + c);
-        float o[4];
-#pragma unroll
-        for (int e = 0; e < 4; ++e) o[e] = (v[j][e] * rstd * wv[e]) * (1.f + sc[e]) + sh[e];
-        u32x2 pk; pk.x = pk2(o[0], o[1]); pk.y = pk2(o[2], o[3]);
-        *(u32x2*)(H + (size_t)row * DM + c) = pk; }
-}
-__global__ void __launch_bounds__(512) k_finalnorm(float* x, const float* w, int nrows) {
-    const int lane = threadIdx.x & 63, row = blockIdx.x * 8 + (threadIdx.x >> 6); if (row >= nrows) return;
-    float* src = x + (size_t)row * DM;
-    f32x4 v[4]; float ss = 0.f;
-#pragma unroll
-    for (int j = 0; j < 4; ++j) { v[j] = *(const f32x4*)(src + (lane + 64 * j) * 4); ss += v[j][0] * v[j][0] + v[j][1] * v[j][1] + v[j][2] * v[j][2] + v[j][3] * v[j][3]; }
-    const float rstd = rsqrtf(wave_sum(ss) * (1.f / DM) + EPS);
-#pragma unroll
-    for (int j = 0; j < 4; ++j) { const int c = (lane + 64 * j) * 4; const f32x4 wv = *(const f32x4*)(w + c);
-        f32x4 o; for (int e = 0; e < 4; ++e) o[e] = v[j][e] * rstd * wv[e];
-        *(f32x4*)(src + c) = o; }
-}
-
 template <class F> __device__ __forceinline__ void epi_for_each(const f32x4 (&acc)[2][2][4][2], const pg8::Unit& u, int wr, int wc, int fr, int fq, F f) {
 #pragma unroll
     for (int ai = 0; ai < 2; ++ai)
@@ -399,16 +304,10 @@
     }
 };
 
-template <class Epi> __global__ void __launch_bounds__(512, 2) k_gemm(pg8::Gemm g, Epi E) {
-    extern __shared__ __attribute__((aligned(16))) unsigned char lds[];
-    pg8::StaticOrder S; S.init(g.M, g.N, (int)gridDim.x, (int)blockIdx.x);
-    pg8::gemm_phase<Epi, pg8::StaticOrder, true, true>((LAS unsigned char*)lds, g, S, E);
-}
-
 constexpr int KS_STRIDE = 272, VS_STRIDE = 136;
 struct AttnArgs { const bf16_t* QA; const bf16_t* KC; const bf16_t* VT; float* STATS; bf16_t* MIX; const float* lamp; const float* subw; int nlat, nunits; };
 template <int PASS> __device__ __forceinline__ void attn_unit(unsigned char* lds, const AttnArgs& A, int unit) {
-    const int tid = threadIdx.x, lane = tid & 63, wid = tid >> 6, r32 = lane & 31, hi = lane >> 5;
+    const int tid = tid_opaque(), lane = tid & 63, wid = tid >> 6, r32 = lane & 31, hi = lane >> 5;
     int b, h, qrow0, nkeys;
     if (unit < A.nlat) { b = unit >> 5; h = (unit >> 3) & 3; qrow0 = b * SEQ + (unit & 7) * 256; nkeys = KEYS; }
     else { const int uc = unit - A.nlat; b = uc >> 2; h = uc & 3; qrow0 = MLAT + b * CTX; nkeys = CTX; }
@@ -505,16 +404,143 @@
                 *(u32x2*)(op + dv) = pk; }
     }
 }
-template <int PASS> __global__ void __launch_bounds__(512, 2) k_attn(AttnArgs A) {
-    __shared__ __attribute__((aligned(16))) unsigned char lds[64 * KS_STRIDE + 128 * VS_STRIDE];
-    for (int u = blockIdx.x; u < A.nunits; u += gridDim.x) attn_unit<PASS>(lds, A, u);
+
+struct P {
+    const float *x, *c, *ctx, *c_ctx, *w_ada, *b_ada, *norm1_w, *norm2_w, *w_in, *lam_qk, *subln_w, *lb_param, *hgrn_norm_w, *w_fnet, *w_out, *w_up, *conv_w, *conv_b, *w_down, *final_norm_w;
+    float* out; unsigned char* ws;
+};
+#define WSP(T, off) ((T*)(p.ws + (off)))
+
+__device__ __forceinline__ void small_tables(const P& p) {
+    const int tid = tid_opaque(); float* lam_out = WSP(float, WS_LAM); float* lb_out = WSP(float, WS_LB); float* rope = WSP(float, WS_ROPE);
+    if (tid < 2) {
+        const float* q = p.lam_qk + tid * 256; float s1 = 0.f, s2 = 0.f;
+        for (int i = 0; i < 64; ++i) { s1 += q[i] * q[64 + i]; s2 += q[128 + i] * q[192 + i]; }
+        const float lam_init = 0.8f - 0.6f * expf(-0.3f * (float)tid);
+        lam_out[tid] = expf(s1) - expf(s2) + lam_init; lam_out[2 + tid] = 1.f - lam_init;
+    }
+    for (int i = tid; i < 512; i += 512) { const float p0 = p.lb_param[i], p1 = p.lb_param[512 + i]; lb_out[i] = 0.f; lb_out[512 + i] = 1.f / (1.f + expf(p0 - p1)); }
+    for (int i = tid; i < 1024; i += 512) { const int pos = i >> 4, j = i & 15; const double f = pow(10000.0, -(double)j / 16.0), a = (double)pos * f; rope[i] = (float)cos(a); rope[1024 + i] = (float)sin(a); }
+}
+__device__ __forceinline__ void adaln_unit(const P& p, unsigned char* lds, int unit) {
+    float (*cs)[1024] = (float (*)[1024])lds; float (*red)[9][64] = (float (*)[9][64])(lds + 9 * 1024 * 4);
+    const int tid = tid_opaque(), li = unit / 96, nb = unit % 96, n = nb * 64 + (tid & 63), ks = tid >> 6; float* mod = WSP(float, WS_MOD);
+    __syncthreads();
+    for (int i = tid; i < 9 * 1024; i += 512) { const int r = i >> 10, k = i & 1023; const float v = r < 8 ? p.c[r * 1024 + k] : p.c_ctx[k]; cs[r][k] = silu_f(v); }
+    __syncthreads();
+    float acc[9];
+#pragma unroll
+    for (int r = 0; r < 9; ++r) acc[r] = 0.f;
+    const float* W = p.w_ada + (size_t)li * 1024 * 6144 + n;
+#pragma unroll 4
+    for (int k = ks * 128; k < ks * 128 + 128; ++k) { const float w = W[(size_t)k * 6144];
+#pragma unroll
+        for (int r = 0; r < 9; ++r) acc[r] += cs[r][k] * w; }
+#pragma unroll
+    for (int r = 0; r < 9; ++r) red[ks][r][tid & 63] = acc[r];
+    __syncthreads();
+    for (int i = tid; i < 9 * 64; i += 512) { const int r = i >> 6, nn = i & 63; float s = p.b_ada[li * 6144 + nb * 64 + nn];
+        for (int q = 0; q < 8; ++q) s += red[q][r][nn];
+        mod[((size_t)li * 9 + r) * 6144 + nb * 64 + nn] = s; }
+}
+__device__ __forceinline__ void transpose_unit(const float* W, int N, bf16_t* WT, int KT, int nt64, int unit, int upperm, unsigned char* lds) {
+    float (*t)[65] = (float (*)[65])lds;
+    const int tid = tid_opaque(), k0 = (unit / nt64) * 32, n0 = (unit % nt64) * 64;
+    __syncthreads();
+    { const int tx = tid & 63, ty = tid >> 6; const int np = n0 + tx; int col = np;
+      if (upperm) { const int tile = np >> 8, w = np & 255; col = w < 128 ? tile * 128 + w : DFF + tile * 128 + (w - 128); }
+#pragma unroll
+      for (int i = ty; i < 32; i += 8) t[i][tx] = W[(size_t)(k0 + i) * N + col]; }
+    __syncthreads();
+    { const int kx = tid & 31, ny = tid >> 5;
+#pragma unroll
+      for (int i = ny; i < 64; i += 16) WT[(size_t)(n0 + i) * KT + k0 + kx] = f2bf(t[kx][i]); }
+}
+__device__ __forceinline__ void fold_unit(const P& p, unsigned char* lds, int unit) {
+    float (*wf)[256] = (float (*)[256])lds;
+    const int tid = tid_opaque(), li = unit >> 7, it = (unit >> 4) & 7, nt = unit & 15, i0 = it * 32, n0 = nt * 64;
+    __syncthreads();
+    for (int i = tid; i < 32 * 256; i += 512) wf[i >> 8][i & 255] = p.w_fnet[((size_t)li * 256 + i0 + (i >> 8)) * 256 + (i & 255)];
+    __syncthreads();
+    const int ii = tid >> 4, n4 = (tid & 15) * 4; const float* wo = p.w_out + ((size_t)li * 1024 + 768) * 1024 + n0 + n4;
+    f32x4 s = {0.f, 0.f, 0.f, 0.f};
+    for (int j = 0; j < 256; ++j) { const f32x4 w = *(const f32x4*)(wo + (size_t)j * 1024); const float a = wf[ii][j]; s[0] += a * w[0]; s[1] += a * w[1]; s[2] += a * w[2]; s[3] += a * w[3]; }
+    bf16_t* o = WSP(bf16_t, WS_WOUT) + (size_t)li * DM * DM + (size_t)(n0 + n4) * DM + 768 + i0 + ii;
+#pragma unroll
+    for (int e = 0; e < 4; ++e) o[(size_t)e * DM] = f2bf(s[e]);
+}
+__device__ __forceinline__ void dftgen_elem(bf16_t* A, int L, int idx) {
+    const int lp = idx / L, kk = idx % L, h = L / 2; const int k = kk <= h ? kk : kk - h;
+    const int ph = (int)(((long)k * lp) % L);
+    float s, c; sincospif(2.0f * (float)ph / (float)L, &s, &c);
+    const float sc = rsqrtf((float)L);
+    A[idx] = f2bf(kk <= h ? c * sc : -s * sc);
+}
+constexpr int TU_WIN = (DM / 32) * (PW / 64), TU_WOUT = (768 / 32) * (DM / 64), TU_WUP = (DM / 32) * (2 * DFF / 64), TU_WDOWN = (DFF / 32) * (DM / 64);
+__device__ __forceinline__ void ffn_weight_units(const P& p, unsigned char* lds, int li, int u) {
+    if (u < TU_WUP) transpose_unit(p.w_up + (size_t)li * DM * 2 * DFF, 2 * DFF, WSP(bf16_t, WS_WUP), DM, 2 * DFF / 64, u, 1, lds);
+    else transpose_unit(p.w_down + (size_t)li * DFF * DM, DM, WSP(bf16_t, WS_WDOWN), DFF, DM / 64, u - TU_WUP, 0, lds);
+}
+__device__ __forceinline__ void ph_prologue(const P& p, unsigned char* lds) {
+    const int G = gridDim.x, bid = blockIdx.x;
+    if (bid == G - 1) small_tables(p);
+    for (int u = bid; u < 192; u += G) adaln_unit(p, lds, u);
+    for (int u = bid; u < 256; u += G) fold_unit(p, lds, u);
+    constexpr int NT = 2 * TU_WIN + 2 * TU_WOUT + TU_WUP + TU_WDOWN;
+    for (int u = bid; u < NT; u += G) {
+        int r = u;
+        if (r < 2 * TU_WIN) { const int li = r / TU_WIN; transpose_unit(p.w_in + (size_t)li * DM * PW, PW, WSP(bf16_t, WS_WIN) + (size_t)li * PW * DM, DM, PW / 64, r % TU_WIN, 0, lds); continue; } r -= 2 * TU_WIN;
+        if (r < 2 * TU_WOUT) { const int li = r / TU_WOUT; transpose_unit(p.w_out + (size_t)li * DM * DM, DM, WSP(bf16_t, WS_WOUT) + (size_t)li * DM * DM, DM, DM / 64, r % TU_WOUT, 0, lds); continue; } r -= 2 * TU_WOUT;
+        ffn_weight_units(p, lds, 0, r);
+    }
+    for (int i = bid * 512 + tid_opaque(); i < SEQ * SEQ; i += G * 512) dftgen_elem(WSP(bf16_t, WS_DFT), SEQ, i);
+    for (int i = bid * 512 + tid_opaque(); i < CTX * CTX; i += G * 512) dftgen_elem(WSP(bf16_t, WS_DFTC), CTX, i);
+}
+
+__device__ __forceinline__ void ph_normmod(const float* xlat, const float* xctx, const float* w, const float* mod, bf16_t* H, int shoff, int nrows) {
+    const int lane = tid_opaque() & 63, wv = tid_opaque() >> 6;
+    for (int row = blockIdx.x * 8 + wv; row < nrows; row += gridDim.x * 8) {
+        const float* src = row < MLAT ? xlat + (size_t)row * DM : xctx + (size_t)(row - MLAT) * DM;
+        const float* mv = mod + (size_t)(row < MLAT ? (row >> 11) : 8) * 6144 + shoff;
+        f32x4 v[4]; float ss = 0.f;
+#pragma unroll
+        for (int j = 0; j < 4; ++j) { v[j] = *(const f32x4*)(src + (lane + 64 * j) * 4); ss += v[j][0] * v[j][0] + v[j][1] * v[j][1] + v[j][2] * v[j][2] + v[j][3] * v[j][3]; }
+        const float rstd = rsqrtf(wave_sum(ss) * (1.f / DM) + EPS);
+#pragma unroll
+        for (int j = 0; j < 4; ++j) { const int c = (lane + 64 * j) * 4;
+            const f32x4 wv4 = *(const f32x4*)(w + c), sh = *(const f32x4*)(mv + c), sc = *(const f32x4*)(mv + 1024 + c);
+            float o[4];
+#pragma unroll
+            for (int e = 0; e < 4; ++e) o[e] = (v[j][e] * rstd * wv4[e]) * (1.f + sc[e]) + sh[e];
+            u32x2 pk; pk.x = pk2(o[0], o[1]); pk.y = pk2(o[2], o[3]);
+            *(u32x2*)(H + (size_t)row * DM + c) = pk; }
+    }
+}
+__device__ __forceinline__ void ph_finalnorm(float* x, const float* w, int nrows) {
+    const int lane = tid_opaque() & 63, wv = tid_opaque() >> 6;
+    for (int row = blockIdx.x * 8 + wv; row < nrows; row += gridDim.x * 8) {
+        float* src = x + (size_t)row * DM;
+        f32x4 v[4]; float ss = 0.f;
+#pragma unroll
+        for (int j = 0; j < 4; ++j) { v[j] = *(const f32x4*)(src + (lane + 64 * j) * 4); ss += v[j][0] * v[j][0] + v[j][1] * v[j][1] + v[j][2] * v[j][2] + v[j][3] * v[j][3]; }
+        const float rstd = rsqrtf(wave_sum(ss) * (1.f / DM) + EPS);
+#pragma unroll
+        for (int j = 0; j < 4; ++j) { const int c = (lane + 64 * j) * 4; const f32x4 wv4 = *(const f32x4*)(w + c);
+            f32x4 o; for (int e = 0; e < 4; ++e) o[e] = v[j][e] * rstd * wv4[e];
+            *(f32x4*)(src + c) = o; }
+    }
+}
+
+template <class Epi> __device__ __forceinline__ void ph_gemm(unsigned char* lds, const pg8::Gemm& g, const Epi& E) {
+    pg8::StaticOrder S; S.init(g.M, g.N, (int)gridDim.x, (int)blockIdx.x);
+    pg8::gemm_phase<Epi, pg8::StaticOrder, true, true>((LAS unsigned char*)lds, g, S, E);
 }
 
 constexpr int LS = 72;
 __device__ __forceinline__ int hg_row(int b, int dir, int cs, int i) {
-    int p = cs * 64 + i;
-    if (p < CTX) return MLAT + b * CTX + (dir ? CTX - 1 - p : p);
-    p -= CTX; return b * SEQ + (dir ? SEQ - 1 - p : p);
+    int q = cs * 64 + i;
+    if (q < CTX) return MLAT + b * CTX + (dir ? CTX - 1 - q : q);
+    q -= CTX; return b * SEQ + (dir ? SEQ - 1 - q : q);
 }
 __device__ __forceinline__ f32x4 mm_tile(const bf16_t* A, const bf16_t* Bt, int tm, int tn, int lane, f32x4 acc) {
     const int r = lane & 15, q = lane >> 4;
@@ -525,11 +551,11 @@
     }
     return acc;
 }
-struct HgArgs { const bf16_t* QH; const bf16_t* VH; const bf16_t* OG; const float* GF; const float* GB; bf16_t* L; float* DC; bf16_t* MIX; const float* wn; const float* lb; int nunits, pad; };
-__global__ void __launch_bounds__(512) k_hgrn_h1(HgArgs A) {
-    __shared__ __attribute__((aligned(16))) bf16_t K2t[64 * LS]; __shared__ __attribute__((aligned(16))) bf16_t Vt[64 * LS]; __shared__ float part[8][64];
-    const int tid = threadIdx.x, lane = tid & 63, wid = tid >> 6, d = tid & 63, p8 = tid >> 6;
-    for (int unit = blockIdx.x; unit < A.nunits; unit += gridDim.x) {
+struct HgArgs { const bf16_t* QH; const bf16_t* VH; const bf16_t* OG; const float* GF; const float* GB; bf16_t* L; float* DC; bf16_t* MIX; const float* wn; const float* lb; };
+__device__ __forceinline__ void ph_hgrn_h1(unsigned char* lds, const HgArgs& A, int nunits) {
+    bf16_t* K2t = (bf16_t*)lds; bf16_t* Vt = K2t + 64 * LS; float (*part)[64] = (float (*)[64])(lds + 2 * 64 * LS * 2);
+    const int tid = tid_opaque(), lane = tid & 63, wid = tid >> 6, d = tid & 63, p8 = tid >> 6;
+    for (int unit = blockIdx.x; unit < nunits; unit += gridDim.x) {
         const int seq = unit / NCH, cs = unit % NCH, dir = seq & 1, bh = seq >> 1, b = bh >> 2, h = bh & 3;
         const float* G = dir ? A.GB : A.GF; const float lbv = A.lb[dir * 256 + h * 64 + d];
         float g[8], c[8]; int rows[8];
@@ -543,7 +569,7 @@
         __syncthreads();
         float off = 0.f, tot = 0.f;
 #pragma unroll
-        for (int p = 0; p < 8; ++p) { const float x = part[p][d]; tot += x; if (p < p8) off += x; }
+        for (int q = 0; q < 8; ++q) { const float x = part[q][d]; tot += x; if (q < p8) off += x; }
 #pragma unroll
         for (int e = 0; e < 8; ++e) { const float cc = c[e] + off; const float k = -expm1f(g[e]); K2t[d * LS + 8 * p8 + e] = f2bf(k * __expf(tot - cc)); }
 #pragma unroll
@@ -558,17 +584,18 @@
             for (int r = 0; r < 4; ++r) Lp[(tm * 16 + 4 * (lane >> 4) + r) * 64 + tn * 16 + (lane & 15)] = f2bf(acc[r]); }
     }
 }
-__global__ void __launch_bounds__(256) k_hgrn_scan(bf16_t* L, const float* DC) {
-    const int idx = blockIdx.x * 256 + threadIdx.x, seq = idx >> 12, e = idx & 4095, d = e & 63;
-    float S = 0.f;
-    for (int cs = 0; cs < NCH; ++cs) { const size_t o = ((size_t)seq * NCH + cs) * 4096 + e; const float lv = bf2f(L[o]); L[o] = f2bf(S); S = DC[((size_t)seq * NCH + cs) * 64 + d] * S + lv; }
-}
-__global__ void __launch_bounds__(512) k_hgrn_h3(HgArgs A, int nlat) {
-    __shared__ __attribute__((aligned(16))) bf16_t Q1[64 * LS]; __shared__ __attribute__((aligned(16))) bf16_t K1[64 * LS]; __shared__ __attribute__((aligned(16))) bf16_t Q2[64 * LS];
-    __shared__ __attribute__((aligned(16))) bf16_t Vt[64 * LS]; __shared__ __attribute__((aligned(16))) bf16_t St[64 * LS]; __shared__ __attribute__((aligned(16))) bf16_t Sm[64 * LS];
-    __shared__ float part[8][64]; __shared__ float Ol[64][65];
-    const int tid = threadIdx.x, lane = tid & 63, wid = tid >> 6, d = tid & 63, p8 = tid >> 6;
-    for (int unit = blockIdx.x; unit < A.nunits; unit += gridDim.x) {
+__device__ __forceinline__ void ph_hgrn_scan(bf16_t* L, const float* DC) {
+    for (int idx = blockIdx.x * 512 + tid_opaque(); idx < 64 * 4096; idx += gridDim.x * 512) {
+        const int seq = idx >> 12, e = idx & 4095, d = e & 63;
+        float S = 0.f;
+        for (int cs = 0; cs < NCH; ++cs) { const size_t o = ((size_t)seq * NCH + cs) * 4096 + e; const float lv = bf2f(L[o]); L[o] = f2bf(S); S = DC[((size_t)seq * NCH + cs) * 64 + d] * S + lv; }
+    }
+}
+__device__ __forceinline__ void ph_hgrn_h3(unsigned char* lds, const HgArgs& A, int nlat, int nunits) {
+    bf16_t* Q1 = (bf16_t*)lds; bf16_t* K1 = Q1 + 64 * LS; bf16_t* Q2 = K1 + 64 * LS; bf16_t* Vt = Q2 + 64 * LS; bf16_t* St = Vt + 64 * LS; bf16_t* Sm = St + 64 * LS;
+    float (*part)[64] = (float (*)[64])(lds + 6 * 64 * LS * 2); float (*Ol)[65] = (float (*)[65])(lds + 6 * 64 * LS * 2 + 8 * 64 * 4);
+    const int tid = tid_opaque(), lane = tid & 63, wid = tid >> 6, d = tid & 63, p8 = tid >> 6;
+    for (int unit = blockIdx.x; unit < nunits; unit += gridDim.x) {
         int b, h, J; bool ctx;
         if (unit < nlat) { ctx = false; b = unit >> 7; h = (unit >> 5) & 3; J = unit & 31; } else { const int uc = unit - nlat; ctx = true; b = uc >> 4; h = (uc >> 2) & 3; J = uc & 3; }
         for (int dir = 0; dir < 2; ++dir) {
@@ -585,7 +612,7 @@
             __syncthreads();
             float off = 0.f, R = 0.f;
 #pragma unroll
-            for (int p = 0; p < 8; ++p) { const float x = part[p][d]; if (p < 4) R += x; if (p < p8) off += x; }
+            for (int q = 0; q < 8; ++q) { const float x = part[q][d]; if (q < 4) R += x; if (q < p8) off += x; }
             const bf16_t* Sp = A.L + ((size_t)seq * NCH + cs) * 4096;
 #pragma unroll
             for (int e = 0; e < 8; ++e) { const int i = 8 * p8 + e; const float cc = c[e] + off, k = -expm1f(g[e]), q = bf2f(A.QH[(size_t)rows[e] * 256 + h * 64 + d]);
@@ -625,9 +652,10 @@
     }
 }
 
-__global__ void __launch_bounds__(512) k_dftprep(const bf16_t* UU, int rowbase, int L, bf16_t* Bt) {
-    __shared__ float F[32][256]; __shared__ float T[2][64];
-    const int tid = threadIdx.x, ntile = L / 32, b = blockIdx.x / ntile, k0 = (blockIdx.x % ntile) * 32, hL = L / 2;
+__device__ __forceinline__ void dftprep_unit(unsigned char* lds, const bf16_t* UU, int rowbase, int L, bf16_t* Bt, int unit) {
+    float (*F)[256] = (float (*)[256])lds; float (*T)[64] = (float (*)[64])(lds + 32 * 256 * 4);
+    const int tid = tid_opaque(), ntile = L / 32, b = unit / ntile, k0 = (unit % ntile) * 32, hL = L / 2;
+    __syncthreads();
     if (tid < 64) { float s, c; sincospif((float)tid / 32.f, &s, &c); T[0][tid] = c * 0.125f; T[1][tid] = s * 0.125f; }
     for (int i = tid; i < 32 * 256; i += 512) { const int r = i >> 8, ch = i & 255, kk = k0 + r; const int k = kk <= hL ? kk : kk - hL;
         const float a = bf2f(UU[(size_t)(rowbase + b * L + k) * 256 + ch]);
@@ -646,98 +674,109 @@
     store8_bf16(op, o); store8_bf16(op + 8, o + 8);
 }
 
-__global__ void __launch_bounds__(256) k_convgate(const bf16_t* U, int nrows, int seqlen, const float* conv_w, const float* conv_b, bf16_t* G, int grow0) {
-    const int idx = blockIdx.x * 256 + threadIdx.x; const int r = idx / 352, j0 = (idx % 352) * 8; if (r >= nrows) return;
-    const int t = r % seqlen; const bool hp = t > 0, hn = t < seqlen - 1;
-    const int cg = (j0 >> 7) * 256 + (j0 & 127), cv = cg + 128;
-    float og[8];
-    const bf16_t* up = U + (size_t)r * 5632;
-    u32x4 z; z.x = z.y = z.z = z.w = 0u;
-    const u32x4 g1 = *(const u32x4*)(up + cg), v1 = *(const u32x4*)(up + cv);
-    const u32x4 g0 = hp ? *(const u32x4*)(up - 5632 + cg) : z, v0 = hp ? *(const u32x4*)(up - 5632 + cv) : z;
-    const u32x4 g2 = hn ? *(const u32x4*)(up + 5632 + cg) : z, v2 = hn ? *(const u32x4*)(up + 5632 + cv) : z;
-    const unsigned G0[4] = {g0.x, g0.y, g0.z, g0.w}, G1[4] = {g1.x, g1.y, g1.z, g1.w}, G2[4] = {g2.x, g2.y, g2.z, g2.w};
-    const unsigned V0[4] = {v0.x, v0.y, v0.z, v0.w}, V1[4] = {v1.x, v1.y, v1.z, v1.w}, V2[4] = {v2.x, v2.y, v2.z, v2.w};
-#pragma unroll
-    for (int e = 0; e < 8; ++e) {
-        const int jg = j0 + e, jv = DFF + j0 + e;
+__device__ __forceinline__ void ph_convgate(const bf16_t* U, int nrows, int seqlen, const float* conv_w, const float* conv_b, bf16_t* G, int grow0) {
+    for (int idx = blockIdx.x * 512 + tid_opaque(); idx < nrows * 352; idx += gridDim.x * 512) {
+        const int r = idx / 352, j0 = (idx % 352) * 8;
+        const int t = r % seqlen; const bool hp = t > 0, hn = t < seqlen - 1;
+        const int cg = (j0 >> 7) * 256 + (j0 & 127), cv = cg + 128;
+        float og[8];
+        const bf16_t* up = U + (size_t)r * 5632;
+        u32x4 z; z.x = z.y = z.z = z.w = 0u;
+        const u32x4 g1 = *(const u32x4*)(up + cg), v1 = *(const u32x4*)(up + cv);
+        const u32x4 g0 = hp ? *(const u32x4*)(up - 5632 + cg) : z, v0 = hp ? *(const u32x4*)(up - 5632 + cv) : z;
+        const u32x4 g2 = hn ? *(const u32x4*)(up + 5632 + cg) : z, v2 = hn ? *(const u32x4*)(up + 5632 + cv) : z;
+        const unsigned G0[4] = {g0.x, g0.y, g0.z, g0.w}, G1[4] = {g1.x, g1.y, g1.z, g1.w}, G2[4] = {g2.x, g2.y, g2.z, g2.w};
+        const unsigned V0[4] = {v0.x, v0.y, v0.z, v0.w}, V1[4] = {v1.x, v1.y, v1.z, v1.w}, V2[4] = {v2.x, v2.y, v2.z, v2.w};
+#pragma unroll
+        for (int e = 0; e < 8; ++e) {
+            const int jg = j0 + e, jv = DFF + j0 + e;
 #define UNPK(W) __uint_as_float((e & 1) ? (W[e >> 1] & 0xffff0000u) : (W[e >> 1] << 16))
-        const float a = conv_w[jg] * UNPK(G0) + conv_w[2 * DFF + jg] * UNPK(G1) + conv_w[4 * DFF + jg] * UNPK(G2) + conv_b[jg];
-        const float c = conv_w[jv] * UNPK(V0) + conv_w[2 * DFF + jv] * UNPK(V1) + conv_w[4 * DFF + jv] * UNPK(V2) + conv_b[jv];
+            const float a = conv_w[jg] * UNPK(G0) + conv_w[2 * DFF + jg] * UNPK(G1) + conv_w[4 * DFF + jg] * UNPK(G2) + conv_b[jg];
+            const float c = conv_w[jv] * UNPK(V0) + conv_w[2 * DFF + jv] * UNPK(V1) + conv_w[4 * DFF + jv] * UNPK(V2) + conv_b[jv];
 #undef UNPK
-        og[e] = silu_f(a) * c;
-    }
-    store8_bf16(G + (size_t)(grow0 + r) * DFF + j0, og);
-}
-
-#define LAUNCH_CHECK(what) do { hipError_t e_ = hipPeekAtLastError(); if (e_ != hipSuccess) fprintf(stderr, "kernel_launch: %s failed: %s\n", what, hipGetErrorName(e_)); } while (0)
-template <class Epi> static void launch_gemm(const pg8::Gemm& g, const Epi& E, hipStream_t stream) {
-    static bool attr = false;
-    if (!attr) { (void)hipFuncSetAttribute((const void*)k_gemm<Epi>, hipFuncAttributeMaxDynamicSharedMemorySize, pg8::STAGE_BYTES); attr = true; }
-    const int units = (g.M / 256) * (g.N / 256); const int grid = units < 256 ? units : 256;
-    hipLaunchKernelGGL(k_gemm<Epi>, dim3(grid), dim3(512), pg8::STAGE_BYTES, stream, g, E);
-    LAUNCH_CHECK("gemm");
-}
-
-extern "C" void kernel_launch(void* const* d_in, const int* in_sizes, int n_in, void* d_out, int out_size, void* d_ws, size_t ws_size, hipStream_t stream) {
-    if (n_in != 20 || ws_size < WS_END || out_size != MLAT * DM) { fprintf(stderr, "kernel_launch: unexpected sizes (n_in %d, ws %zu, out %d)\n", n_in, ws_size, out_size); return; }
-    const float* x = (const float*)d_in[0]; const float* c = (const float*)d_in[1]; const float* ctx = (const float*)d_in[2]; const float* c_ctx = (const float*)d_in[3];
-    const float* w_ada = (const float*)d_in[4]; const float* b_ada = (const float*)d_in[5]; const float* norm1_w = (const float*)d_in[6]; const float* norm2_w = (const float*)d_in[7];
-    const float* w_in = (const float*)d_in[8]; const float* lam_qk = (const float*)d_in[9]; const float* subln_w = (const float*)d_in[10]; const float* lb_param = (const float*)d_in[11];
-    const float* hgrn_norm_w = (const float*)d_in[12]; const float* w_fnet = (const float*)d_in[13]; const float* w_out = (const float*)d_in[14]; const float* w_up = (const float*)d_in[15];
-    const float* conv_w = (const float*)d_in[16]; const float* conv_b = (const float*)d_in[17]; const float* w_down = (const float*)d_in[18]; const float* final_norm_w = (const float*)d_in[19];
-    unsigned char* ws = (unsigned char*)d_ws; float* out = (float*)d_out;
-    float* MOD = (float*)(ws + WS_MOD); float* LAM = (float*)(ws + WS_LAM); float* LB = (float*)(ws + WS_LB); float* ROPE = (float*)(ws + WS_ROPE); float* STATS = (float*)(ws + WS_STATS);
-    bf16_t* WIN = (bf16_t*)(ws + WS_WIN); bf16_t* WOUT = (bf16_t*)(ws + WS_WOUT); bf16_t* WUP = (bf16_t*)(ws + WS_WUP); bf16_t* WDOWN = (bf16_t*)(ws + WS_WDOWN);
-    bf16_t* DFT = (bf16_t*)(ws + WS_DFT); bf16_t* DFTC = (bf16_t*)(ws + WS_DFTC); float* CTXX = (float*)(ws + WS_CTXX); bf16_t* H = (bf16_t*)(ws + WS_H); bf16_t* MIX = H;
-    bf16_t* QA = (bf16_t*)(ws + WS_QA); bf16_t* KC = (bf16_t*)(ws + WS_KC); bf16_t* VT = (bf16_t*)(ws + WS_VT); bf16_t* QH = (bf16_t*)(ws + WS_QH); bf16_t* VH = (bf16_t*)(ws + WS_VH);
-    bf16_t* OG = (bf16_t*)(ws + WS_OG); bf16_t* UU = (bf16_t*)(ws + WS_UU); float* GF = (float*)(ws + WS_GF); float* GB = (float*)(ws + WS_GB);
-    bf16_t* LBUF = (bf16_t*)(ws + WS_L); float* DC = (float*)(ws + WS_DC); bf16_t* BT = (bf16_t*)(ws + WS_BT); bf16_t* BTC = (bf16_t*)(ws + WS_BTC); float* FOLD = (float*)(ws + WS_FOLD);
-    bf16_t* GBUF = (bf16_t*)(ws + WS_G); bf16_t* UCH = (bf16_t*)(ws + WS_UCH);
-
-    hipLaunchKernelGGL(k_small, dim3(1), dim3(256), 0, stream, lam_qk, lb_param, LAM, LB, ROPE);
-    hipLaunchKernelGGL(k_adaln, dim3(192), dim3(512), 0, stream, c, c_ctx, w_ada, b_ada, MOD);
-    hipLaunchKernelGGL(k_fold, dim3(4, 256, 2), dim3(256), 0, stream, w_fnet, w_out, FOLD);
-    for (int li = 0; li < 2; ++li) {
-        hipLaunchKernelGGL(k_transpose, dim3(PW / 32, DM / 32), dim3(256), 0, stream, w_in + (size_t)li * DM * PW, (const float*)nullptr, WIN + (size_t)li * PW * DM, DM, DM, PW, 0);
-        hipLaunchKernelGGL(k_transpose, dim3(DM / 32, DM / 32), dim3(256), 0, stream, w_out + (size_t)li * DM * DM, (const float*)(FOLD + (size_t)li * 256 * DM), WOUT + (size_t)li * DM * DM, 768, DM, DM, 0);
-    }
-    hipLaunchKernelGGL(k_dftgen, dim3(SEQ * SEQ / 256), dim3(256), 0, stream, DFT, SEQ);
-    hipLaunchKernelGGL(k_dftgen, dim3(CTX * CTX / 256), dim3(256), 0, stream, DFTC, CTX);
-    LAUNCH_CHECK("prologue");
-
+            og[e] = silu_f(a) * c;
+        }
+        store8_bf16(G + (size_t)(grow0 + r) * DFF + j0, og);
+    }
+}
+
+namespace cg = cooperative_groups;
+constexpr int LDS_BYTES = pg8::STAGE_BYTES;
+__global__ void __launch_bounds__(512, 2) mega_fwd(P p) {
+    extern __shared__ __attribute__((aligned(16))) unsigned char lds[];
+    cg::grid_group grid = cg::this_grid();
+    float* out = p.out;
+    float* MOD = WSP(float, WS_MOD); float* LAM = WSP(float, WS_LAM); float* LB = WSP(float, WS_LB); float* ROPE = WSP(float, WS_ROPE); float* STATS = WSP(float, WS_STATS);
+    bf16_t* WIN = WSP(bf16_t, WS_WIN); bf16_t* WOUT = WSP(bf16_t, WS_WOUT); bf16_t* WUP = WSP(bf16_t, WS_WUP); bf16_t* WDOWN = WSP(bf16_t, WS_WDOWN);
+    bf16_t* DFT = WSP(bf16_t, WS_DFT); bf16_t* DFTC = WSP(bf16_t, WS_DFTC); float* CTXX = WSP(float, WS_CTXX); bf16_t* H = WSP(bf16_t, WS_H); bf16_t* MIX = H;
+    bf16_t* QA = WSP(bf16_t, WS_QA); bf16_t* KC = WSP(bf16_t, WS_KC); bf16_t* VT = WSP(bf16_t, WS_VT); bf16_t* QH = WSP(bf16_t, WS_QH); bf16_t* VH = WSP(bf16_t, WS_VH);
+    bf16_t* OG = WSP(bf16_t, WS_OG); bf16_t* UU = WSP(bf16_t, WS_UU); float* GF = WSP(float, WS_GF); float* GB = WSP(float, WS_GB);
+    bf16_t* LBUF = WSP(bf16_t, WS_L); float* DC = WSP(float, WS_DC); bf16_t* BT = WSP(bf16_t, WS_BT); bf16_t* BTC = WSP(bf16_t, WS_BTC);
+    bf16_t* GBUF = WSP(bf16_t, WS_G); bf16_t* UCH = WSP(bf16_t, WS_UCH);
+    const int G = gridDim.x, bid = blockIdx.x;
+
+    ph_prologue(p, lds);
+    grid.sync();
     for (int li = 0; li < 2; ++li) {
         const bool last = li == 1; const float* mod = MOD + (size_t)li * 9 * 6144;
-        const float* xl = li == 0 ? x : out; const float* xc = li == 0 ? ctx : CTXX;
-        hipLaunchKernelGGL(k_transpose, dim3(2 * DFF / 32, DM / 32), dim3(256), 0, stream, w_up + (size_t)li * DM * 2 * DFF, (const float*)nullptr, WUP, DM, DM, 2 * DFF, 1);
-        hipLaunchKernelGGL(k_transpose, dim3(DM / 32, DFF / 32), dim3(256), 0, stream, w_down + (size_t)li * DFF * DM, (const float*)nullptr, WDOWN, DFF, DFF, DM, 0);
-        hipLaunchKernelGGL(k_normmod, dim3(MTOT / 8), dim3(512), 0, stream, xl, xc, norm1_w + li * DM, mod, H, 0, MTOT);
-        { pg8::Gemm g{H, WIN + (size_t)li * PW * DM, MTOT, PW, DM}; EpiInProj E{QA, KC, VT, QH, VH, OG, UU, GF, GB, ROPE, LB + li * 512}; launch_gemm(g, E, stream); }
-        { AttnArgs A{QA, KC, VT, STATS, MIX, LAM + li, subln_w + li * 128, 256, last ? 256 : 288};
-          hipLaunchKernelGGL(k_attn<1>, dim3(A.nunits), dim3(512), 0, stream, A);
-          hipLaunchKernelGGL(k_attn<2>, dim3(A.nunits), dim3(512), 0, stream, A); LAUNCH_CHECK("attn"); }
-        { HgArgs A{QH, VH, OG, GF, GB, LBUF, DC, MIX, hgrn_norm_w + li * 64, LB + li * 512, 64 * NCH};
-          hipLaunchKernelGGL(k_hgrn_h1, dim3(1024), dim3(512), 0, stream, A);
-          hipLaunchKernelGGL(k_hgrn_scan, dim3(64 * 4096 / 256), dim3(256), 0, stream, LBUF, (const float*)DC);
-          A.nunits = last ? 1024 : 1024 + 128;
-          hipLaunchKernelGGL(k_hgrn_h3, dim3(A.nunits), dim3(512), 0, stream, A, 1024); LAUNCH_CHECK("hgrn"); }
-        hipLaunchKernelGGL(k_dftprep, dim3(NB * SEQ / 32), dim3(512), 0, stream, (const bf16_t*)UU, 0, SEQ, BT);
-        { pg8::Gemm g{DFT, BT, SEQ, NB * 256, SEQ}; EpiDft E{MIX, 0, SEQ}; launch_gemm(g, E, stream); }
-        if (!last) {
-            hipLaunchKernelGGL(k_dftprep, dim3(NB * CTX / 32), dim3(512), 0, stream, (const bf16_t*)UU, MLAT, CTX, BTC);
-            pg8::Gemm g{DFTC, BTC, CTX, NB * 256, CTX}; EpiDft E{MIX, MLAT, CTX}; launch_gemm(g, E, stream);
-        }
+        const float* xl = li == 0 ? p.x : (const float*)out; const float* xc = li == 0 ? p.ctx : (const float*)CTXX;
+        ph_normmod(xl, xc, p.norm1_w + li * DM, mod, H, 0, MTOT);
+        if (li == 1) for (int u = bid; u < TU_WUP + TU_WDOWN; u += G) ffn_weight_units(p, lds, 1, u);
+        grid.sync();
+        { pg8::Gemm g{H, WIN + (size_t)li * PW * DM, MTOT, PW, DM, 0}; EpiInProj E{QA, KC, VT, QH, VH, OG, UU, GF, GB, ROPE, LB + li * 512}; ph_gemm(lds, g, E); }
+        grid.sync();
+        const AttnArgs AA{QA, KC, VT, STATS, MIX, LAM + li, p.subln_w + li * 128, 256, last ? 256 : 288};
+        const HgArgs HA{QH, VH, OG, GF, GB, LBUF, DC, MIX, p.hgrn_norm_w + li * 64, LB + li * 512};
+        for (int u = bid; u < AA.nunits; u += G) attn_unit<1>(lds, AA, u);
+        __syncthreads();
+        ph_hgrn_h1(lds, HA, 64 * NCH);
+        for (int u = bid; u < NB * SEQ / 32; u += G) dftprep_unit(lds, UU, 0, SEQ, BT, u);
+        if (!last) for (int u = bid; u < NB * CTX / 32; u += G) dftprep_unit(lds, UU, MLAT, CTX, BTC, u);
+        grid.sync();
+        for (int u = bid; u < AA.nunits; u += G) attn_unit<2>(lds, AA, u);
+        ph_hgrn_scan(LBUF, DC);
+        __syncthreads();
+        { pg8::Gemm g{DFT, BT, SEQ, NB * 256, SEQ, 0}; EpiDft E{MIX, 0, SEQ}; ph_gemm(lds, g, E); }
+        if (!last) { pg8::Gemm g{DFTC, BTC, CTX, NB * 256, CTX, 0}; EpiDft E{MIX, MLAT, CTX}; ph_gemm(lds, g, E); }
+        grid.sync();
+        ph_hgrn_h3(lds, HA, 1024, last ? 1024 : 1024 + 128);
+        grid.sync();
         const int Mff = last ? MLAT : MTOT;
-        { pg8::Gemm g{MIX, WOUT + (size_t)li * DM * DM, Mff, DM, DM}; EpiResid E{xl, xc, out, CTXX, mod, 2048}; launch_gemm(g, E, stream); }
-        hipLaunchKernelGGL(k_normmod, dim3(Mff / 8), dim3(512), 0, stream, (const float*)out, (const float*)CTXX, norm2_w + li * DM, mod, H, 3072, Mff);
+        { pg8::Gemm g{MIX, WOUT + (size_t)li * DM * DM, Mff, DM, DM, 0}; EpiResid E{xl, xc, out, CTXX, mod, 2048, 0}; ph_gemm(lds, g, E); }
+        grid.sync();
+        ph_normmod(out, CTXX, p.norm2_w + li * DM, mod, H, 3072, Mff);
+        grid.sync();
         for (int r0 = 0; r0 < Mff; r0 += 4096) {
             const int nr = (Mff - r0) < 4096 ? (Mff - r0) : 4096;
-            pg8::Gemm g{H + (size_t)r0 * DM, WUP, nr, 2 * DFF, DM}; EpiStoreBf16 E{UCH, 2 * DFF}; launch_gemm(g, E, stream);
-            hipLaunchKernelGGL(k_convgate, dim3(nr * 352 / 256), dim3(256), 0, stream, (const bf16_t*)UCH, nr, r0 < MLAT ? SEQ : CTX, conv_w + (size_t)li * 3 * 2 * DFF, conv_b + (size_t)li * 2 * DFF, GBUF, r0);
+            { pg8::Gemm g{H + (size_t)r0 * DM, WUP, nr, 2 * DFF, DM, 0}; EpiStoreBf16 E{UCH, 2 * DFF, 0}; ph_gemm(lds, g, E); }
+            grid.sync();
+            ph_convgate(UCH, nr, r0 < MLAT ? SEQ : CTX, p.conv_w + (size_t)li * 3 * 2 * DFF, p.conv_b + (size_t)li * 2 * DFF, GBUF, r0);
+            grid.sync();
         }
-        { pg8::Gemm g{GBUF, WDOWN, Mff, DM, DFF}; EpiResid E{out, CTXX, out, CTXX, mod, 5120}; launch_gemm(g, E, stream); }
-        LAUNCH_CHECK("layer");
-    }
-    hipLaunchKernelGGL(k_finalnorm, dim3(MLAT / 8), dim3(512), 0, stream, out, final_norm_w, MLAT);
-    LAUNCH_CHECK("final");
-}
+        { pg8::Gemm g{GBUF, WDOWN, Mff, DM, DFF, 0}; EpiResid E{out, CTXX, out, CTXX, mod, 5120, 0}; ph_gemm(lds, g, E); }
+        grid.sync();
+    }
+    ph_finalnorm(out, p.final_norm_w, MLAT);
+}
+
+extern "C" void kernel_launch(void* const* d_in, const int* in_sizes, int n_in, void* d_out, int out_size, void* d_ws, size_t ws_size, hipStream_t stream) {
+    static int grid = 0;
+    if (grid == 0) {
+        if (n_in != 20 || ws_size < WS_END || out_size != MLAT * DM) { fprintf(stderr, "kernel_launch: unexpected sizes (n_in %d, ws %zu, out %d)\n", n_in, ws_size, out_size); grid = -1; return; }
+        int dev = 0, cus = 0, per_cu = 0;
+        (void)hipGetDevice(&dev); (void)hipDeviceGetAttribute(&cus, hipDeviceAttributeMultiprocessorCount, dev);
+        (void)hipFuncSetAttribute((const void*)mega_fwd, hipFuncAttributeMaxDynamicSharedMemorySize, LDS_BYTES);
+        if (hipOccupancyMaxActiveBlocksPerMultiprocessor(&per_cu, (const void*)mega_fwd, 512, LDS_BYTES) != hipSuccess || per_cu < 1) { fprintf(stderr, "kernel_launch: occupancy query failed (%d)\n", per_cu); per_cu = 1; }
+        (void)hipGetLastError();
+        if (per_cu > 1) per_cu = 1;
+        grid = cus * per_cu;
+    }
+    if (grid < 0) return;
+    P p{};
+    const float** pp = (const float**)&p;
+    for (int i = 0; i < 20; ++i) pp[i] = (const float*)d_in[i];
+    p.out = (float*)d_out; p.ws = (unsigned char*)d_ws;
+    void* args[] = {&p};
+    hipError_t e = hipLaunchCooperativeKernel((const void*)mega_fwd, dim3(grid), dim3(512), args, LDS_BYTES, stream);
+    if (e != hipSuccess) fprintf(stderr, "kernel_launch: cooperative launch failed: %s (grid %d)\n", hipGetErrorString(e), grid);
+}
```
